# Performance work log

Measured on AMD Instinct MI355X. Metric: run time of the kernel, lower is better.

## Reference

```python
"""One inference step of a hybrid diffusion / flow-matching trunk (DEPTH post-norm layers, shared weights)
serving a context-encoding group and a denoising group.

Layer pattern: even layers = multi-scale retention (bidirectional, chunkwise) || differential attention as
parallel head groups behind one combined input projection and one output projection; odd layers = windowed
GQA with per-head sink (banded blocks) || bidirectional chunked GLA, same layout; every layer followed by a
squared-ReLU MLP. Each sub-layer: x <- LayerNorm(ALPHA * x + gate * f(x * (1 + scale) + shift)), with
(shift, scale, gate) from SiLU(cond) through a per-layer linear map (cond = c for latents, c_ctx for context).

Inputs:
  x_prompt     (BATCH, SEQ, D_MODEL)            context tokens of new requests
  x_sample     (DEC_BATCH, DEC_SEQ, D_MODEL)    noisy latent tokens (flattened grid, GRID_W columns)
  c            (DEC_BATCH, D_MODEL)             conditioning vectors of the denoising requests
  state_ret    (DEC_BATCH, N_EVEN, 2, H_RET, DK_RET, DV_RET)   final context retention states (fwd, bwd)
  cache_diff_k (DEC_BATCH, N_EVEN, H_DIFF, 2, PAST_LEN, DH_DIFF) context keys (k1, k2) of diff attention
  cache_diff_v (DEC_BATCH, N_EVEN, H_DIFF, PAST_LEN, DV_DIFF)   context values of diff attention
  cache_swa_k  (DEC_BATCH, N_ODD, KV_SWA, PAST_LEN, DH_SWA)     context keys of windowed GQA
  cache_swa_v  (DEC_BATCH, N_ODD, KV_SWA, PAST_LEN, DH_SWA)     context values of windowed GQA
  state_gla    (DEC_BATCH, N_ODD, 2, H_GLA, DK_GLA, DV_GLA)   final context GLA states (fwd, bwd)
  then the weights.
Returns (y_prompt, y_sample, state_ret, cache_diff_k, cache_diff_v, cache_swa_k, cache_swa_v, state_gla):
  y_prompt (BATCH, SEQ, D_MODEL), y_sample (DEC_BATCH, DEC_SEQ, D_MODEL), and the context tensors of group (i)
  in the layouts above with leading dim BATCH and context length SEQ.
"""
import math, functools
import jax, jax.numpy as jnp
from jax import lax
import numpy as np

D_MODEL = 1024
BATCH = 16
SEQ = 256
DEPTH = 4
DEC_BATCH = 4
DEC_SEQ = 2048
PAST_LEN = 256

GRID_W = 64
MIX_HALF = D_MODEL // 2
H_RET = 4
DV_RET = MIX_HALF // H_RET
DK_RET = DV_RET // 2
RET_CHUNK = 128
H_DIFF = 4
DV_DIFF = MIX_HALF // H_DIFF
DH_DIFF = DV_DIFF // 2
Q_BLOCK = 128
H_SWA = 8
KV_SWA = 2
SWA_GROUP = H_SWA // KV_SWA
DH_SWA = MIX_HALF // H_SWA
WINDOW = 128
SWA_BLOCK = 128
H_GLA = 4
DV_GLA = MIX_HALF // H_GLA
DK_GLA = DV_GLA // 2
GLA_RANK = 16
GLA_TAU = 16.0
GLA_CHUNK = 16
D_FF = 4 * D_MODEL
ROPE_BASE = 10000.0
N_EVEN = (DEPTH + 1) // 2
N_ODD = DEPTH // 2
ALPHA = (2 * DEPTH) ** 0.25
BETA = (8 * DEPTH) ** -0.25
EVEN_SPLITS = (H_RET * DK_RET, H_RET * DK_RET, H_RET * DV_RET, H_RET * DV_RET,
               H_DIFF * 2 * DH_DIFF, H_DIFF * 2 * DH_DIFF, H_DIFF * DV_DIFF)
ODD_SPLITS = (H_SWA * DH_SWA, KV_SWA * DH_SWA, KV_SWA * DH_SWA, H_GLA * DK_GLA, H_GLA * DK_GLA,
              H_GLA * DV_GLA, H_GLA * DV_GLA, 2 * GLA_RANK)
EVEN_IN = sum(EVEN_SPLITS)
ODD_IN = sum(ODD_SPLITS)
EVEN_OUT = H_RET * DV_RET + H_DIFF * DV_DIFF
ODD_OUT = H_SWA * DH_SWA + H_GLA * DV_GLA


def _split(t, sizes):
    return jnp.split(t, [int(i) for i in np.cumsum(sizes)[:-1]], axis=-1)


def _heads(t, n):
    B, T, _ = t.shape
    return t.reshape(B, T, n, -1).transpose(0, 2, 1, 3)


def _merge_heads(t):
    B, H, T, d = t.shape
    return t.transpose(0, 2, 1, 3).reshape(B, T, H * d)


def _diff_heads(t):
    B, T, _ = t.shape
    return t.reshape(B, T, H_DIFF, 2, DH_DIFF).transpose(0, 2, 3, 1, 4)


def _layer_norm(x, g, b, eps=1e-5):
    xf = x.astype(jnp.float32)
    mu = jnp.mean(xf, axis=-1, keepdims=True)
    var = jnp.mean(jnp.square(xf - mu), axis=-1, keepdims=True)
    y = (xf - mu) * lax.rsqrt(var + eps) * g.astype(jnp.float32) + b.astype(jnp.float32)
    return y.astype(x.dtype)


def _head_norm(t, eps=1e-5):
    tf = t.astype(jnp.float32)
    mu = jnp.mean(tf, axis=-1, keepdims=True)
    var = jnp.mean(jnp.square(tf - mu), axis=-1, keepdims=True)
    return (tf - mu) * lax.rsqrt(var + eps)


def _axial_rope(rows, dim):
    row = jnp.repeat(jnp.arange(rows), GRID_W).astype(jnp.float32)
    col = jnp.tile(jnp.arange(GRID_W), rows).astype(jnp.float32)
    half = dim // 2
    freqs = ROPE_BASE ** (-jnp.arange(0, half, 2, dtype=jnp.float32) / half)
    ar = row[:, None] * freqs
    ac = col[:, None] * freqs
    return (jnp.cos(ar), jnp.sin(ar), jnp.cos(ac), jnp.sin(ac))


def _rot_half(x, cos, sin):
    x1, x2 = jnp.split(x, 2, axis=-1)
    return jnp.concatenate([x1 * cos - x2 * sin, x2 * cos + x1 * sin], axis=-1)


def _apply_axial_rope(x, tabs):
    cr, sr, cc, sc = tabs
    xf = x.astype(jnp.float32)
    xr, xc = jnp.split(xf, 2, axis=-1)
    return jnp.concatenate([_rot_half(xr, cr, sr), _rot_half(xc, cc, sc)], axis=-1).astype(x.dtype)


def _sink_softmax(logits, sink):
    full = jnp.concatenate([logits, jnp.broadcast_to(sink, logits.shape[:-1] + (1,))], axis=-1)
    return jax.nn.softmax(full, axis=-1)[..., :-1]


def _retention_dir(q, k, v, log_gamma, s0):
    B, H, T, dk = q.shape
    dv = v.shape[-1]
    C = RET_CHUNK
    N = T // C
    qc = q.reshape(B, H, N, C, dk)
    kc = k.reshape(B, H, N, C, dk)
    vc = v.reshape(B, H, N, C, dv)
    pos = jnp.arange(C, dtype=jnp.float32)
    dist = pos[:, None] - pos[None, :]
    dmat = jnp.where(dist >= 0, jnp.exp(log_gamma[:, None, None] * jnp.maximum(dist, 0.0)), 0.0)
    scores = jnp.einsum('bhnid,bhnjd->bhnij', qc, kc) * dmat[None, :, None]
    o_intra = jnp.einsum('bhnij,bhnje->bhnie', scores, vc)
    k_w = jnp.exp(log_gamma[:, None] * (C - 1 - pos))
    u = jnp.einsum('bhnjd,hj,bhnje->bhnde', kc, k_w, vc)
    chunk_decay = jnp.exp(log_gamma * C)[None, :, None, None]

    def step(s, uu):
        return chunk_decay * s + uu, s

    s_fin, s_prev = lax.scan(step, s0, jnp.moveaxis(u, 2, 0))
    q_w = jnp.exp(log_gamma[:, None] * (pos + 1.0))
    o_inter = jnp.einsum('bhnid,hi,nbhde->bhnie', qc, q_w, s_prev)
    return (o_intra + o_inter).reshape(B, H, T, dv), s_fin


def _bidir_retention(q, k, v, log_g, s0f, s0b):
    f32 = jnp.float32
    q, k, v = q.astype(f32), k.astype(f32), v.astype(f32)
    o_f, s_f = _retention_dir(q, k, v, log_g[0], s0f.astype(f32))
    fl = lambda t: jnp.flip(t, axis=2)
    o_b, s_b = _retention_dir(fl(q), fl(k), fl(v), log_g[1], s0b.astype(f32))
    return o_f + fl(o_b), s_f, s_b


def _gla_dir(q, k, v, log_a, s0):
    B, H, T, dk = q.shape
    dv = v.shape[-1]
    C = GLA_CHUNK
    N = T // C
    qc = q.reshape(B, H, N, C, dk)
    kc = k.reshape(B, H, N, C, dk)
    vc = v.reshape(B, H, N, C, dv)
    b = jnp.cumsum(log_a.reshape(B, H, N, C, dk), axis=3)
    causal = jnp.tril(jnp.ones((C, C), dtype=bool))
    rel = jnp.where(causal[:, :, None], b[:, :, :, :, None, :] - b[:, :, :, None, :, :], -jnp.inf)
    attn = jnp.einsum('bhnid,bhnjd,bhnijd->bhnij', qc, kc, jnp.exp(rel))
    o_intra = jnp.einsum('bhnij,bhnje->bhnie', attn, vc)
    b_last = b[:, :, :, -1:, :]
    u = jnp.einsum('bhnjd,bhnje->bhnde', kc * jnp.exp(b_last - b), vc)
    decay = jnp.exp(b_last[:, :, :, 0, :])

    def step(s, xs):
        d, uu = xs
        return d[..., None] * s + uu, s

    s_fin, s_prev = lax.scan(step, s0, (jnp.moveaxis(decay, 2, 0), jnp.moveaxis(u, 2, 0)))
    o_inter = jnp.einsum('bhnid,nbhde->bhnie', qc * jnp.exp(b), s_prev)
    return (o_intra + o_inter).reshape(B, H, T, dv), s_fin


def _gla_log_gates(glr, w2, b2):
    B, T, _ = glr.shape
    z = jnp.einsum('btdr,drk->dbtk', glr.reshape(B, T, 2, GLA_RANK), w2) + b2[:, None, None, :]
    log_a = jax.nn.log_sigmoid(z.astype(jnp.float32)) / GLA_TAU
    return log_a.reshape(2, B, T, H_GLA, DK_GLA).transpose(0, 1, 3, 2, 4)


def _bidir_gla(q, k, v, log_a, s0f, s0b):
    f32 = jnp.float32
    q, k, v = q.astype(f32), k.astype(f32), v.astype(f32)
    o_f, s_f = _gla_dir(q, k, v, log_a[0], s0f.astype(f32))
    fl = lambda t: jnp.flip(t, axis=2)
    o_b, s_b = _gla_dir(fl(q), fl(k), fl(v), fl(log_a[1]), s0b.astype(f32))
    return o_f + fl(o_b), s_f, s_b


def _diff_lambda(p, lam_init):
    p = p.astype(jnp.float32)
    return jnp.exp(jnp.sum(p[0] * p[1])) - jnp.exp(jnp.sum(p[2] * p[3])) + lam_init


def _diff_core(q, k, v, lam):
    s = jnp.einsum('bhmqd,bhmkd->bhmqk', q, k).astype(jnp.float32) * DH_DIFF ** -0.5
    p = jax.nn.softmax(s, axis=-1)
    w = p[:, :, 0] - lam * p[:, :, 1]
    return jnp.einsum('bhqk,bhkd->bhqd', w.astype(v.dtype), v)


def _sink_attention_ctx(q, k, v, sink):
    B, KV, G, L, dh = q.shape
    s = jnp.einsum('bkgqd,bkld->bkgql', q, k).astype(jnp.float32) * dh ** -0.5
    p = _sink_softmax(s, sink.astype(jnp.float32).reshape(KV, G)[None, :, :, None, None])
    o = jnp.einsum('bkgql,bkld->bkgqd', p.astype(v.dtype), v)
    return o.reshape(B, KV * G, L, dh)


def _banded_sink_attention(q, k, v, k_ctx, v_ctx, sink):
    B, KV, G, T, dh = q.shape
    W = SWA_BLOCK
    NB = T // W
    L = k_ctx.shape[2]

    def band(t):
        tp = jnp.pad(t, ((0, 0), (0, 0), (W, W), (0, 0))).reshape(B, KV, NB + 2, W, dh)
        return jnp.concatenate([tp[:, :, :-2], tp[:, :, 1:-1], tp[:, :, 2:]], axis=3)

    kb, vb = band(k), band(v)
    qb = q.reshape(B, KV, G, NB, W, dh)
    scale = dh ** -0.5
    s_loc = jnp.einsum('bkgnqd,bknjd->bkgnqj', qb, kb).astype(jnp.float32) * scale
    s_ctx = jnp.einsum('bkgnqd,bkld->bkgnql', qb, k_ctx).astype(jnp.float32) * scale
    blk = jnp.arange(NB)[:, None, None]
    qpos = blk * W + jnp.arange(W)[None, :, None]
    kpos = (blk - 1) * W + jnp.arange(3 * W)[None, None, :]
    allowed = (kpos >= 0) & (kpos < T) & (jnp.abs(qpos - kpos) <= WINDOW)
    s_loc = jnp.where(allowed, s_loc, -jnp.inf)
    p = _sink_softmax(jnp.concatenate([s_ctx, s_loc], axis=-1),
                      sink.astype(jnp.float32).reshape(KV, G)[None, :, :, None, None, None])
    p = p.astype(v.dtype)
    o = (jnp.einsum('bkgnql,bkld->bkgnqd', p[..., :L], v_ctx)
         + jnp.einsum('bkgnqj,bknjd->bkgnqd', p[..., L:], vb))
    return o.reshape(B, KV * G, T, dh)


def _even_ctx(h, w_in, w_out, log_g, lam, lam_init):
    B, L, _ = h.shape
    rq, rk, rv, rg, dq, dk, dv = _split(h @ w_in, EVEN_SPLITS)
    zero = jnp.zeros((B, H_RET, DK_RET, DV_RET), jnp.float32)
    o_r, s_f, s_b = _bidir_retention(_heads(rq, H_RET), _heads(rk, H_RET) * DK_RET ** -0.5,
                                     _heads(rv, H_RET), log_g, zero, zero)
    ret = _merge_heads(_head_norm(o_r)).astype(h.dtype) * jax.nn.silu(rg)
    q2, k2, v2 = _diff_heads(dq), _diff_heads(dk), _heads(dv, H_DIFF)
    o_d = _diff_core(q2, k2, v2, lam)
    diff = _merge_heads(_head_norm(o_d)).astype(h.dtype) * (1.0 - lam_init)
    out = jnp.concatenate([ret, diff], axis=-1) @ w_out
    return out, (jnp.stack([s_f, s_b], axis=1), k2, v2)


def _even_latent(h, rope, w_in, w_out, log_g, lam, lam_init, st_ret, ck, cv):
    B, T, _ = h.shape
    rq, rk, rv, rg, dq, dk, dv = _split(h @ w_in, EVEN_SPLITS)
    o_r, _, _ = _bidir_retention(_heads(rq, H_RET), _heads(rk, H_RET) * DK_RET ** -0.5,
                                 _heads(rv, H_RET), log_g, st_ret[:, 0], st_ret[:, 1])
    ret = _merge_heads(_head_norm(o_r)).astype(h.dtype) * jax.nn.silu(rg)
    q2 = _apply_axial_rope(_diff_heads(dq), rope)
    k_all = jnp.concatenate([ck, _apply_axial_rope(_diff_heads(dk), rope)], axis=3)
    v_all = jnp.concatenate([cv, _heads(dv, H_DIFF)], axis=2)
    qb = jnp.moveaxis(q2.reshape(B, H_DIFF, 2, T // Q_BLOCK, Q_BLOCK, DH_DIFF), 3, 0)
    ob = lax.map(lambda qq: _diff_core(qq, k_all, v_all, lam), qb)
    o_d = jnp.moveaxis(ob, 0, 2).reshape(B, H_DIFF, T, DV_DIFF)
    diff = _merge_heads(_head_norm(o_d)).astype(h.dtype) * (1.0 - lam_init)
    return jnp.concatenate([ret, diff], axis=-1) @ w_out, ()


def _odd_ctx(h, w_in, w_out, sink, w2, b2):
    B, L, _ = h.shape
    sq, sk, sv, gq, gk, gv, gr, glr = _split(h @ w_in, ODD_SPLITS)
    q = _heads(sq, H_SWA).reshape(B, KV_SWA, SWA_GROUP, L, DH_SWA)
    k, v = _heads(sk, KV_SWA), _heads(sv, KV_SWA)
    swa = _merge_heads(_sink_attention_ctx(q, k, v, sink))
    zero = jnp.zeros((B, H_GLA, DK_GLA, DV_GLA), jnp.float32)
    o_g, s_f, s_b = _bidir_gla(_heads(gq, H_GLA) * DK_GLA ** -0.5, _heads(gk, H_GLA), _heads(gv, H_GLA),
                               _gla_log_gates(glr, w2, b2), zero, zero)
    gla = _merge_heads(_head_norm(o_g)).astype(h.dtype) * jax.nn.silu(gr)
    out = jnp.concatenate([swa, gla], axis=-1) @ w_out
    return out, (k, v, jnp.stack([s_f, s_b], axis=1))


def _odd_latent(h, rope, w_in, w_out, sink, w2, b2, ck, cv, st_gla):
    B, T, _ = h.shape
    sq, sk, sv, gq, gk, gv, gr, glr = _split(h @ w_in, ODD_SPLITS)
    q = _apply_axial_rope(_heads(sq, H_SWA), rope).reshape(B, KV_SWA, SWA_GROUP, T, DH_SWA)
    k = _apply_axial_rope(_heads(sk, KV_SWA), rope)
    v = _heads(sv, KV_SWA)
    swa = _merge_heads(_banded_sink_attention(q, k, v, ck, cv, sink))
    o_g, _, _ = _bidir_gla(_heads(gq, H_GLA) * DK_GLA ** -0.5, _heads(gk, H_GLA), _heads(gv, H_GLA),
                           _gla_log_gates(glr, w2, b2), st_gla[:, 0], st_gla[:, 1])
    gla = _merge_heads(_head_norm(o_g)).astype(h.dtype) * jax.nn.silu(gr)
    return jnp.concatenate([swa, gla], axis=-1) @ w_out, ()


def _block(x, mod, mixer, g, b, w1, w2):
    sh1, sc1, gt1, sh2, sc2, gt2 = jnp.split(mod, 6, axis=-1)
    mix, aux = mixer(x * (1 + sc1) + sh1)
    x = _layer_norm(ALPHA * x + gt1 * mix, g[0], b[0])
    hf = x * (1 + sc2) + sh2
    ff = jnp.square(jax.nn.relu(hf @ w1)) @ w2
    x = _layer_norm(ALPHA * x + gt2 * ff, g[1], b[1])
    return x, aux


def setup_inputs(seed: int = 0) -> dict:
    key = jax.random.key(seed)
    ks = jax.random.split(key, 26)
    f32 = jnp.float32
    nrm = lambda k, shape, s: jax.random.normal(k, shape, f32) * s
    D, L = D_MODEL, PAST_LEN
    ret_base = jnp.asarray(np.log(-np.log1p(-(2.0 ** (-5.0 - np.arange(H_RET)))))).astype(f32)
    return {
        'x_prompt': nrm(ks[0], (BATCH, SEQ, D), 1.0),
        'x_sample': nrm(ks[1], (DEC_BATCH, DEC_SEQ, D), 1.0),
        'c': nrm(ks[2], (DEC_BATCH, D), 1.0),
        'state_ret': nrm(ks[3], (DEC_BATCH, N_EVEN, 2, H_RET, DK_RET, DV_RET), 0.5),
        'cache_diff_k': nrm(ks[4], (DEC_BATCH, N_EVEN, H_DIFF, 2, L, DH_DIFF), 1.0),
        'cache_diff_v': nrm(ks[5], (DEC_BATCH, N_EVEN, H_DIFF, L, DV_DIFF), 1.0),
        'cache_swa_k': nrm(ks[6], (DEC_BATCH, N_ODD, KV_SWA, L, DH_SWA), 1.0),
        'cache_swa_v': nrm(ks[7], (DEC_BATCH, N_ODD, KV_SWA, L, DH_SWA), 1.0),
        'state_gla': nrm(ks[8], (DEC_BATCH, N_ODD, 2, H_GLA, DK_GLA, DV_GLA), 0.5),
        'c_ctx': nrm(ks[9], (D,), 1.0),
        'w_mod': nrm(ks[10], (DEPTH, D, 6 * D), 0.5 * D ** -0.5),
        'b_mod': nrm(ks[11], (DEPTH, 6 * D), 0.02),
        'ln_g': 1.0 + nrm(ks[12], (DEPTH, 2, D), 0.02),
        'ln_b': nrm(ks[13], (DEPTH, 2, D), 0.02),
        'w_in_even': nrm(ks[14], (N_EVEN, D, EVEN_IN), D ** -0.5),
        'w_out_even': nrm(ks[15], (N_EVEN, EVEN_OUT, D), BETA * EVEN_OUT ** -0.5),
        'ret_decay': ret_base[None, None, :] + nrm(ks[16], (N_EVEN, 2, H_RET), 0.05),
        'diff_lam': nrm(ks[17], (N_EVEN, 4, DH_DIFF), 0.1),
        'w_in_odd': nrm(ks[18], (N_ODD, D, ODD_IN), D ** -0.5),
        'w_out_odd': nrm(ks[19], (N_ODD, ODD_OUT, D), BETA * ODD_OUT ** -0.5),
        'swa_sink': nrm(ks[20], (N_ODD, H_SWA), 0.5),
        'gla_w2': nrm(ks[21], (N_ODD, 2, GLA_RANK, H_GLA * DK_GLA), GLA_RANK ** -0.5),
        'gla_b': nrm(ks[22], (N_ODD, 2, H_GLA * DK_GLA), 0.1),
        'w_ff1': nrm(ks[23], (DEPTH, D, D_FF), D ** -0.5),
        'w_ff2': nrm(ks[24], (DEPTH, D_FF, D), BETA * D_FF ** -0.5),
    }


def reference(x_prompt, x_sample, c, state_ret, cache_diff_k, cache_diff_v, cache_swa_k, cache_swa_v,
              state_gla, c_ctx, w_mod, b_mod, ln_g, ln_b, w_in_even, w_out_even, ret_decay, diff_lam,
              w_in_odd, w_out_odd, swa_sink, gla_w2, gla_b, w_ff1, w_ff2):
    T = x_sample.shape[1]
    rows = T // GRID_W
    rope_diff = _axial_rope(rows, DH_DIFF)
    rope_swa = _axial_rope(rows, DH_SWA)
    mod_ctx = jnp.einsum('d,lde->le', jax.nn.silu(c_ctx), w_mod) + b_mod
    mod_lat = jnp.einsum('bd,lde->lbe', jax.nn.silu(c), w_mod) + b_mod[:, None, :]
    xp, xs = x_prompt, x_sample
    new_ret, new_dk, new_dv, new_sk, new_sv, new_gla = [], [], [], [], [], []
    for l in range(DEPTH):
        mc = mod_ctx[l][None, None, :]
        ml = mod_lat[l][:, None, :]
        if l % 2 == 0:
            e = l // 2
            log_g = -jnp.exp(ret_decay[e].astype(jnp.float32))
            lam_init = 0.8 - 0.6 * math.exp(-0.3 * l)
            lam = _diff_lambda(diff_lam[e], lam_init)
            ctx_mix = functools.partial(_even_ctx, w_in=w_in_even[e], w_out=w_out_even[e], log_g=log_g,
                                        lam=lam, lam_init=lam_init)
            xp, (s_r, k_c, v_c) = _block(xp, mc, ctx_mix, ln_g[l], ln_b[l], w_ff1[l], w_ff2[l])
            new_ret.append(s_r)
            new_dk.append(k_c)
            new_dv.append(v_c)
            lat_mix = functools.partial(_even_latent, rope=rope_diff, w_in=w_in_even[e], w_out=w_out_even[e],
                                        log_g=log_g, lam=lam, lam_init=lam_init, st_ret=state_ret[:, e],
                                        ck=cache_diff_k[:, e], cv=cache_diff_v[:, e])
            xs, _ = _block(xs, ml, lat_mix, ln_g[l], ln_b[l], w_ff1[l], w_ff2[l])
        else:
            o = l // 2
            ctx_mix = functools.partial(_odd_ctx, w_in=w_in_odd[o], w_out=w_out_odd[o], sink=swa_sink[o],
                                        w2=gla_w2[o], b2=gla_b[o])
            xp, (k_c, v_c, s_g) = _block(xp, mc, ctx_mix, ln_g[l], ln_b[l], w_ff1[l], w_ff2[l])
            new_sk.append(k_c)
            new_sv.append(v_c)
            new_gla.append(s_g)
            lat_mix = functools.partial(_odd_latent, rope=rope_swa, w_in=w_in_odd[o], w_out=w_out_odd[o],
                                        sink=swa_sink[o], w2=gla_w2[o], b2=gla_b[o], ck=cache_swa_k[:, o],
                                        cv=cache_swa_v[:, o], st_gla=state_gla[:, o])
            xs, _ = _block(xs, ml, lat_mix, ln_g[l], ln_b[l], w_ff1[l], w_ff2[l])
    state_ret_new = jnp.stack(new_ret, axis=1)
    cache_diff_k_new = jnp.stack(new_dk, axis=1)
    cache_diff_v_new = jnp.stack(new_dv, axis=1)
    cache_swa_k_new = jnp.stack(new_sk, axis=1)
    cache_swa_v_new = jnp.stack(new_sv, axis=1)
    state_gla_new = jnp.stack(new_gla, axis=1)
    return (xp, xs, state_ret_new, cache_diff_k_new, cache_diff_v_new, cache_swa_k_new, cache_swa_v_new, state_gla_new)
```

## Files before the change

### kernel.hip

```cpp
#include <hip/hip_runtime.h>
#include <hip/hip_cooperative_groups.h>
#include <cstdio>
namespace cg = cooperative_groups;

typedef unsigned short u16;
typedef __bf16 b16x8 __attribute__((ext_vector_type(8)));
typedef __bf16 b16x2 __attribute__((ext_vector_type(2)));
typedef float f32x16 __attribute__((ext_vector_type(16)));
typedef float f32x4 __attribute__((ext_vector_type(4)));
typedef float f32x2 __attribute__((ext_vector_type(2)));
typedef unsigned u32x4 __attribute__((ext_vector_type(4)));
typedef unsigned u32x2 __attribute__((ext_vector_type(2)));

#define DI __device__ __forceinline__
#define MFMA(a, b, c) __builtin_amdgcn_mfma_f32_32x32x16_bf16((a), (b), (c), 0, 0, 0)

#ifndef ONE_LAUNCH
#define ONE_LAUNCH 1
#endif

constexpr int D = 1024, FF = 4096, MC = 4096, MTOK = 12288, LDP = 3072;
constexpr int NPH = 38;
constexpr float ALPHA = 1.681792830507429f;
constexpr float LOG2E = 1.4426950408889634f;

constexpr size_t WS_WT_IN_E = 0;
constexpr size_t WS_WT_OUT_E = WS_WT_IN_E + (size_t)2 * 3072 * 1024 * 2;
constexpr size_t WS_WT_IN_O = WS_WT_OUT_E + (size_t)2 * 1024 * 1024 * 2;
constexpr size_t WS_WT_OUT_O = WS_WT_IN_O + (size_t)2 * 2432 * 1024 * 2;
constexpr size_t WS_WT_FF1 = WS_WT_OUT_O + (size_t)2 * 1024 * 1024 * 2;
constexpr size_t WS_WT_FF2 = WS_WT_FF1 + (size_t)4 * 4096 * 1024 * 2;
constexpr size_t WS_CK_DIFF = WS_WT_FF2 + (size_t)4 * 4096 * 1024 * 2;
constexpr size_t WS_CVT_DIFF = WS_CK_DIFF + (size_t)4 * 2 * 4 * 2 * 256 * 64 * 2;
constexpr size_t WS_CK_SWA = WS_CVT_DIFF + (size_t)4 * 2 * 4 * 128 * 256 * 2;
constexpr size_t WS_CVT_SWA = WS_CK_SWA + (size_t)4 * 2 * 2 * 256 * 64 * 2;
constexpr size_t WS_MOD = WS_CVT_SWA + (size_t)4 * 2 * 2 * 64 * 256 * 2;
constexpr size_t WS_ROPE = WS_MOD + (size_t)4 * 5 * 6144 * 4;
constexpr size_t WS_H = WS_ROPE + (size_t)2048 * 32 * 2 * 4;
constexpr size_t WS_PROJ = WS_H + (size_t)MTOK * 1024 * 2;
constexpr size_t WS_PROJT = WS_PROJ + (size_t)MTOK * LDP * 2;
constexpr size_t WS_FFH = WS_PROJ;
constexpr size_t WS_LIN_U = WS_PROJT + (size_t)1280 * MTOK * 2;
constexpr size_t WS_LIN_S = WS_LIN_U + (size_t)1536 * 8192 * 4;
constexpr size_t WS_LIN_DEC = WS_LIN_S + (size_t)1536 * 8192 * 2;
constexpr size_t WS_BAR = WS_LIN_DEC + (size_t)1536 * 64 * 4;
constexpr size_t WS_END = WS_BAR + 16384;
static_assert(WS_PROJ + (size_t)MTOK * FF * 2 <= WS_LIN_U, "FFH alias overflow");

constexpr size_t OUT_X = 0;
constexpr size_t OUT_STATE_RET = 12582912;
constexpr size_t OUT_DIFF_K = 14680064;
constexpr size_t OUT_DIFF_V = 18874368;
constexpr size_t OUT_SWA_K = 23068672;
constexpr size_t OUT_SWA_V = 24117248;
constexpr size_t OUT_STATE_GLA = 25165824;

struct Params {
  const float *x_prompt, *x_sample, *c, *state_ret, *cache_diff_k, *cache_diff_v, *cache_swa_k, *cache_swa_v, *state_gla, *c_ctx,
      *w_mod, *b_mod, *ln_g, *ln_b, *w_in_even, *w_out_even, *ret_decay, *diff_lam, *w_in_odd, *w_out_odd, *swa_sink, *gla_w2,
      *gla_b, *w_ff1, *w_ff2;
  float* out;
  char* ws;
  int ph_lo, ph_hi;
};

DI int tid_() { int t = threadIdx.x; asm volatile("" : "+v"(t)); return t; }
DI int bid_() { int b = blockIdx.x; asm volatile("" : "+s"(b)); return b; }
DI unsigned pk2(float a, float b) {
  b16x2 v = __builtin_convertvector((f32x2){a, b}, b16x2);
  return __builtin_bit_cast(unsigned, v);
}
DI float bflo(unsigned u) { return __uint_as_float(u << 16); }
DI float bfhi(unsigned u) { return __uint_as_float(u & 0xffff0000u); }
DI float bf2f(u16 h) { return __uint_as_float(((unsigned)h) << 16); }
DI b16x8 as_b8(u32x4 v) { return __builtin_bit_cast(b16x8, v); }
DI float siluf(float x) { return x / (1.f + __expf(-x)); }
DI int mod_index(int row) { return row < MC ? 0 : 1 + ((row - MC) >> 11); }
DI u32x4 scale8(u32x4 raw, const float* f) {
  u32x4 o;
#pragma unroll
  for (int i = 0; i < 4; ++i) o[i] = pk2(bflo(raw[i]) * f[2 * i], bfhi(raw[i]) * f[2 * i + 1]);
  return o;
}

enum { EPI_PROJ = 0, EPI_RESID = 1, EPI_RELU2 = 2 };

DI int tr_row(bool even, int col) {
  if (even) {
    if (col >= 256 && col < 1024) return col - 256;
    if (col >= 2560 && col < 3072) return col - 2560 + 768;
    return -1;
  }
  if (col >= 640 && col < 768) return col - 640;
  if (col >= 1024 && col < 1792) return col - 1024 + 128;
  return -1;
}

template <int EPI>
DI void gemm_phase(const Params& p, int layer, const u16* __restrict__ A, int lda, const u16* __restrict__ Bt, int K, int tilesN,
                   int goff, char* lds) {
  u16* As = (u16*)lds;
  u16* Bs = As + 2 * 128 * 72;
  const int t = tid_(), l = t & 63, w = t >> 6, wm = w >> 1, wn = w & 1, c = l & 31, hf = l >> 5;
  const int lrow = t >> 3, lch = t & 7;
  const int nk = K >> 6;
  const int ntiles = (MTOK / 128) * tilesN;
  const bool even = (layer & 1) == 0;
  const int eo = layer >> 1;
  float* X = p.out + OUT_X;
  for (int tile = bid_(); tile < ntiles; tile += gridDim.x) {
    const int tm = tile / tilesN, tn = tile - tm * tilesN;
    const u16* Ag = A + (size_t)(tm * 128 + lrow) * lda + lch * 8;
    const u16* Bg = Bt + (size_t)(tn * 128 + lrow) * K + lch * 8;
    f32x16 acc[2][2];
#pragma unroll
    for (int i = 0; i < 2; ++i)
#pragma unroll
      for (int j = 0; j < 2; ++j)
#pragma unroll
        for (int r = 0; r < 16; ++r) acc[i][j][r] = 0.f;
    u32x4 ra[4], rb[4];
#pragma unroll
    for (int i = 0; i < 4; ++i) {
      ra[i] = *(const u32x4*)(Ag + (size_t)i * 32 * lda);
      rb[i] = *(const u32x4*)(Bg + (size_t)i * 32 * K);
    }
#pragma unroll
    for (int i = 0; i < 4; ++i) {
      *(u32x4*)(As + (lrow + 32 * i) * 72 + lch * 8) = ra[i];
      *(u32x4*)(Bs + (lrow + 32 * i) * 72 + lch * 8) = rb[i];
    }
    __syncthreads();
    for (int kt = 0; kt < nk; ++kt) {
      const int cur = kt & 1;
      if (kt + 1 < nk) {
#pragma unroll
        for (int i = 0; i < 4; ++i) {
          ra[i] = *(const u32x4*)(Ag + (size_t)i * 32 * lda + (kt + 1) * 64);
          rb[i] = *(const u32x4*)(Bg + (size_t)i * 32 * K + (kt + 1) * 64);
        }
      }
      const u16* ab = As + cur * 128 * 72 + (wm * 64 + c) * 72 + hf * 8;
      const u16* bb = Bs + cur * 128 * 72 + (wn * 64 + c) * 72 + hf * 8;
#pragma unroll
      for (int ks = 0; ks < 4; ++ks) {
        b16x8 a0 = *(const b16x8*)(ab + ks * 16);
        b16x8 a1 = *(const b16x8*)(ab + 32 * 72 + ks * 16);
        b16x8 b0 = *(const b16x8*)(bb + ks * 16);
        b16x8 b1 = *(const b16x8*)(bb + 32 * 72 + ks * 16);
        acc[0][0] = MFMA(a0, b0, acc[0][0]);
        acc[0][1] = MFMA(a0, b1, acc[0][1]);
        acc[1][0] = MFMA(a1, b0, acc[1][0]);
        acc[1][1] = MFMA(a1, b1, acc[1][1]);
      }
      if (kt + 1 < nk) {
        const int nx = cur ^ 1;
#pragma unroll
        for (int i = 0; i < 4; ++i) {
          *(u32x4*)(As + nx * 128 * 72 + (lrow + 32 * i) * 72 + lch * 8) = ra[i];
          *(u32x4*)(Bs + nx * 128 * 72 + (lrow + 32 * i) * 72 + lch * 8) = rb[i];
        }
      }
      __syncthreads();
    }
    const int rowt = tm * 128;
    if (EPI == EPI_RESID) {
      const float* gate = (const float*)(p.ws + WS_MOD) + (size_t)(layer * 5 + mod_index(rowt)) * 6144 + goff;
#pragma unroll
      for (int mt = 0; mt < 2; ++mt)
#pragma unroll
        for (int nt = 0; nt < 2; ++nt) {
          const int col = tn * 128 + wn * 64 + nt * 32 + c;
          const float g = gate[col];
#pragma unroll
          for (int r = 0; r < 16; ++r) {
            const int row = rowt + wm * 64 + mt * 32 + 8 * (r >> 2) + 4 * hf + (r & 3);
            float* px = X + (size_t)row * D + col;
            *px = ALPHA * (*px) + g * acc[mt][nt][r];
          }
        }
    } else if (EPI == EPI_RELU2) {
      u16* FFH = (u16*)(p.ws + WS_FFH);
#pragma unroll
      for (int mt = 0; mt < 2; ++mt)
#pragma unroll
        for (int nt = 0; nt < 2; ++nt) {
          const int col = tn * 128 + wn * 64 + nt * 32 + c;
#pragma unroll
          for (int r = 0; r < 16; ++r) {
            const int row = rowt + wm * 64 + mt * 32 + 8 * (r >> 2) + 4 * hf + (r & 3);
            float v = fmaxf(acc[mt][nt][r], 0.f);
            FFH[(size_t)row * FF + col] = (u16)(pk2(v * v, 0.f) & 0xffffu);
          }
        }
    } else {
      u16* PROJ = (u16*)(p.ws + WS_PROJ);
      u16* PROJT = (u16*)(p.ws + WS_PROJT);
      const f32x2* ROPE = (const f32x2*)(p.ws + WS_ROPE);
      const bool latent = rowt >= MC;
#pragma unroll
      for (int mt = 0; mt < 2; ++mt)
#pragma unroll
        for (int nt = 0; nt < 2; ++nt) {
          const int colb = tn * 128 + wn * 64 + nt * 32;
          const int col = colb + c;
          const int rowb = rowt + wm * 64 + mt * 32;
          float v[16];
#pragma unroll
          for (int r = 0; r < 16; ++r) v[r] = acc[mt][nt][r];
          const bool rope = latent && (even ? (colb >= 1536 && colb < 2560) : (colb < 640));
          if (rope) {
#pragma unroll
            for (int r = 0; r < 16; ++r) {
              const int row = rowb + 8 * (r >> 2) + 4 * hf + (r & 3);
              const int tpos = (row - MC) & 2047;
              const float partner = __shfl_xor(v[r], 16);
              const f32x2 cs = ROPE[tpos * 32 + nt * 16 + (c & 15)];
              v[r] = (c & 16) ? (v[r] * cs[0] + partner * cs[1]) : (v[r] * cs[0] - partner * cs[1]);
            }
          }
#pragma unroll
          for (int r = 0; r < 16; ++r) {
            const int row = rowb + 8 * (r >> 2) + 4 * hf + (r & 3);
            PROJ[(size_t)row * LDP + col] = (u16)(pk2(v[r], 0.f) & 0xffffu);
          }
          const int trb = tr_row(even, colb);
          if (trb >= 0) {
#pragma unroll
            for (int g = 0; g < 4; ++g) {
              u32x2 pv;
              pv[0] = pk2(v[4 * g], v[4 * g + 1]);
              pv[1] = pk2(v[4 * g + 2], v[4 * g + 3]);
              *(u32x2*)(PROJT + (size_t)(trb + c) * MTOK + rowb + 8 * g + 4 * hf) = pv;
            }
          }
          if (!latent) {
            float* dst = nullptr;
            int ldt = 64;
            const int b = rowb >> 8;
            if (even) {
              if (colb >= 2048 && colb < 2560) {
                const int j = col - 2048;
                dst = p.out + OUT_DIFF_K + ((size_t)((b * 2 + eo) * 8 + (j >> 6)) * 256) * 64 + (j & 63);
              } else if (colb >= 2560) {
                const int j = col - 2560;
                dst = p.out + OUT_DIFF_V + ((size_t)((b * 2 + eo) * 4 + (j >> 7)) * 256) * 128 + (j & 127);
                ldt = 128;
              }
            } else {
              if (colb >= 512 && colb < 640) {
                const int j = col - 512;
                dst = p.out + OUT_SWA_K + ((size_t)((b * 2 + eo) * 2 + (j >> 6)) * 256) * 64 + (j & 63);
              } else if (colb >= 640 && colb < 768) {
                const int j = col - 640;
                dst = p.out + OUT_SWA_V + ((size_t)((b * 2 + eo) * 2 + (j >> 6)) * 256) * 64 + (j & 63);
              }
            }
            if (dst) {
#pragma unroll
              for (int r = 0; r < 16; ++r) {
                const int tt = (rowb & 255) + 8 * (r >> 2) + 4 * hf + (r & 3);
                dst[(size_t)tt * ldt] = v[r];
              }
            }
          }
        }
    }
  }
}

struct KSeg {
  const u16* k0;
  const u16* k1;
  int ldk;
  const u16* vt;
  int ldv;
  int ntiles;
  int kpos0;
  int masked;
};

template <int DV, int NMAP>
DI void attn_gload(const KSeg& s, int j, int t, u32x4 (&rk)[NMAP * 2], u32x4 (&rv)[DV / 32]) {
#pragma unroll
  for (int i = 0; i < 2; ++i) {
    const int idx = t + 256 * i, row = idx >> 3, ch = idx & 7;
    rk[i] = *(const u32x4*)(s.k0 + (size_t)(j * 64 + row) * s.ldk + ch * 8);
    if (NMAP == 2) rk[2 + i] = *(const u32x4*)(s.k1 + (size_t)(j * 64 + row) * s.ldk + ch * 8);
  }
#pragma unroll
  for (int i = 0; i < DV / 32; ++i) {
    const int idx = t + 256 * i, row = idx >> 3, ch = idx & 7;
    rv[i] = *(const u32x4*)(s.vt + (size_t)row * s.ldv + j * 64 + ch * 8);
  }
}

template <int DV, bool DIFF>
DI void attn_item(const u16* q0, const u16* q1, int ldq, const KSeg& sA, const KSeg& sB, int qpos0, float sinkv, bool has_sink,
                  float lam, float outscale, u16* outp, char* lds) {
  constexpr int NMAP = DIFF ? 2 : 1;
  constexpr int NDT = DV / 32;
  u16* Ks = (u16*)lds;
  u16* Vs = Ks + NMAP * 64 * 72;
  float* Ex = (float*)lds;
  const int t = tid_(), l = t & 63, w = t >> 6, c = l & 31, hf = l >> 5;
  const int map = DIFF ? (w >> 1) : 0;
  const int qt = DIFF ? (w & 1) : w;
  const u16* qp = (map ? q1 : q0) + (size_t)(qt * 32 + c) * ldq + hf * 8;
  b16x8 qf[4];
#pragma unroll
  for (int ks = 0; ks < 4; ++ks) qf[ks] = *(const b16x8*)(qp + ks * 16);
  f32x16 O[NDT];
#pragma unroll
  for (int d = 0; d < NDT; ++d)
#pragma unroll
    for (int r = 0; r < 16; ++r) O[d][r] = 0.f;
  float m_run, l_run;
  if (has_sink) {
    m_run = sinkv * LOG2E;
    l_run = hf == 0 ? 1.f : 0.f;
  } else {
    m_run = -INFINITY;
    l_run = 0.f;
  }
  const float SC = 0.125f * LOG2E;
  const int ntot = sA.ntiles + sB.ntiles;
  u32x4 rk[NMAP * 2], rv[NDT];
  if (sA.ntiles > 0) attn_gload<DV, NMAP>(sA, 0, t, rk, rv);
  else attn_gload<DV, NMAP>(sB, 0, t, rk, rv);
  const int qpos = qpos0 + qt * 32 + c;
  for (int it = 0; it < ntot; ++it) {
    __syncthreads();
#pragma unroll
    for (int i = 0; i < 2; ++i) {
      const int idx = t + 256 * i, row = idx >> 3, ch = idx & 7;
      *(u32x4*)(Ks + row * 72 + ch * 8) = rk[i];
      if (NMAP == 2) *(u32x4*)(Ks + (64 + row) * 72 + ch * 8) = rk[2 + i];
    }
#pragma unroll
    for (int i = 0; i < NDT; ++i) {
      const int idx = t + 256 * i, row = idx >> 3, ch = idx & 7;
      *(u32x4*)(Vs + row * 72 + ch * 8) = rv[i];
    }
    __syncthreads();
    if (it + 1 < ntot) {
      const int nx = it + 1;
      if (nx < sA.ntiles) attn_gload<DV, NMAP>(sA, nx, t, rk, rv);
      else attn_gload<DV, NMAP>(sB, nx - sA.ntiles, t, rk, rv);
    }
    const bool inA = it < sA.ntiles;
    const int masked = inA ? sA.masked : sB.masked;
    const int kbase = inA ? (sA.kpos0 + it * 64) : (sB.kpos0 + (it - sA.ntiles) * 64);
    f32x16 s0, s1;
#pragma unroll
    for (int r = 0; r < 16; ++r) { s0[r] = 0.f; s1[r] = 0.f; }
    const u16* kb = Ks + map * 64 * 72 + c * 72 + hf * 8;
#pragma unroll
    for (int ks = 0; ks < 4; ++ks) {
      b16x8 a0 = *(const b16x8*)(kb + ks * 16);
      b16x8 a1 = *(const b16x8*)(kb + 32 * 72 + ks * 16);
      s0 = MFMA(a0, qf[ks], s0);
      s1 = MFMA(a1, qf[ks], s1);
    }
    float mx = -INFINITY;
#pragma unroll
    for (int r = 0; r < 16; ++r) {
      float v0 = s0[r] * SC, v1 = s1[r] * SC;
      if (!DIFF && masked) {
        const int d0 = qpos - (kbase + 8 * (r >> 2) + 4 * hf + (r & 3));
        const int d1 = d0 - 32;
        if (d0 > 128 || d0 < -128) v0 = -INFINITY;
        if (d1 > 128 || d1 < -128) v1 = -INFINITY;
      }
      s0[r] = v0;
      s1[r] = v1;
      mx = fmaxf(mx, fmaxf(v0, v1));
    }
    mx = fmaxf(mx, __shfl_xor(mx, 32));
    const float m_new = fmaxf(m_run, mx);
    const float alpha = __builtin_amdgcn_exp2f(m_run - m_new);
    m_run = m_new;
    float rs = 0.f;
#pragma unroll
    for (int r = 0; r < 16; ++r) {
      s0[r] = __builtin_amdgcn_exp2f(s0[r] - m_new);
      s1[r] = __builtin_amdgcn_exp2f(s1[r] - m_new);
      rs += s0[r] + s1[r];
    }
    l_run = l_run * alpha + rs;
#pragma unroll
    for (int d = 0; d < NDT; ++d)
#pragma unroll
      for (int r = 0; r < 16; ++r) O[d][r] *= alpha;
#pragma unroll
    for (int mt = 0; mt < 2; ++mt) {
#pragma unroll
      for (int u = 0; u < 2; ++u) {
        u32x4 pr;
#pragma unroll
        for (int i = 0; i < 4; ++i)
          pr[i] = mt == 0 ? pk2(s0[8 * u + 2 * i], s0[8 * u + 2 * i + 1]) : pk2(s1[8 * u + 2 * i], s1[8 * u + 2 * i + 1]);
        const b16x8 pb = as_b8(pr);
#pragma unroll
        for (int d = 0; d < NDT; ++d) {
          const u16* vb = Vs + (d * 32 + c) * 72 + mt * 32 + 16 * u + 4 * hf;
          const u32x2 lo = *(const u32x2*)vb;
          const u32x2 hi = *(const u32x2*)(vb + 8);
          u32x4 av;
          av[0] = lo[0]; av[1] = lo[1]; av[2] = hi[0]; av[3] = hi[1];
          O[d] = MFMA(as_b8(av), pb, O[d]);
        }
      }
    }
  }
  const float ltot = l_run + __shfl_xor(l_run, 32);
  const float inv = 1.f / ltot;
#pragma unroll
  for (int d = 0; d < NDT; ++d)
#pragma unroll
    for (int r = 0; r < 16; ++r) O[d][r] *= inv;
  if (!DIFF) {
#pragma unroll
    for (int d = 0; d < NDT; ++d)
#pragma unroll
      for (int g = 0; g < 4; ++g) {
        u32x2 pv;
        pv[0] = pk2(O[d][4 * g], O[d][4 * g + 1]);
        pv[1] = pk2(O[d][4 * g + 2], O[d][4 * g + 3]);
        *(u32x2*)(outp + (size_t)(qt * 32 + c) * D + d * 32 + 8 * g + 4 * hf) = pv;
      }
  } else {
    __syncthreads();
    if (map == 1) {
#pragma unroll
      for (int d = 0; d < NDT; ++d)
#pragma unroll
        for (int g = 0; g < 4; ++g) {
          f32x4 v = {O[d][4 * g], O[d][4 * g + 1], O[d][4 * g + 2], O[d][4 * g + 3]};
          *(f32x4*)(Ex + (qt * 32 + c) * (DV + 4) + d * 32 + 8 * g + 4 * hf) = v;
        }
    }
    __syncthreads();
    if (map == 0) {
      float sum = 0.f;
#pragma unroll
      for (int d = 0; d < NDT; ++d)
#pragma unroll
        for (int g = 0; g < 4; ++g) {
          const f32x4 v = *(const f32x4*)(Ex + (qt * 32 + c) * (DV + 4) + d * 32 + 8 * g + 4 * hf);
#pragma unroll
          for (int i = 0; i < 4; ++i) {
            O[d][4 * g + i] -= lam * v[i];
            sum += O[d][4 * g + i];
          }
        }
      sum += __shfl_xor(sum, 32);
      const float mean = sum * (1.f / DV);
      float sq = 0.f;
#pragma unroll
      for (int d = 0; d < NDT; ++d)
#pragma unroll
        for (int r = 0; r < 16; ++r) {
          const float dlt = O[d][r] - mean;
          sq += dlt * dlt;
        }
      sq += __shfl_xor(sq, 32);
      const float rstd = rsqrtf(sq * (1.f / DV) + 1e-5f) * outscale;
#pragma unroll
      for (int d = 0; d < NDT; ++d)
#pragma unroll
        for (int g = 0; g < 4; ++g) {
          u32x2 pv;
          pv[0] = pk2((O[d][4 * g] - mean) * rstd, (O[d][4 * g + 1] - mean) * rstd);
          pv[1] = pk2((O[d][4 * g + 2] - mean) * rstd, (O[d][4 * g + 3] - mean) * rstd);
          *(u32x2*)(outp + (size_t)(qt * 32 + c) * D + d * 32 + 8 * g + 4 * hf) = pv;
        }
    }
  }
}

struct LinCfg {
  int qcol, kcol, ktb, vtb, gcol, mixcol;
  float qscale, kscale;
  bool gla;
};
DI LinCfg lin_cfg(bool even) {
  LinCfg c;
  if (even) { c.qcol = 0; c.kcol = 256; c.ktb = 0; c.vtb = 256; c.gcol = 1024; c.mixcol = 0; c.qscale = 1.f; c.kscale = 0.125f; c.gla = false; }
  else { c.qcol = 768; c.kcol = 1024; c.ktb = 128; c.vtb = 384; c.gcol = 1792; c.mixcol = 512; c.qscale = 0.125f; c.kscale = 1.f; c.gla = true; }
  return c;
}

DI void fill_B(const Params& p, int layer, int tok0, int h, int dir, float* Bl, float* scr) {
  const int t = tid_();
  const bool even = (layer & 1) == 0;
  const int eo = layer >> 1;
  __syncthreads();
  if (even) {
    const float lg = -__expf(p.ret_decay[(eo * 2 + dir) * 4 + h]);
    for (int idx = t; idx < 4096; idx += 256) {
      const int j = idx >> 6, dd = idx & 63;
      Bl[j * 65 + dd] = (float)(dir ? (64 - j) : (j + 1)) * lg;
    }
    __syncthreads();
    return;
  }
  const u16* glr = (const u16*)(p.ws + WS_PROJ) + (size_t)tok0 * LDP + 2304 + dir * 16;
  for (int idx = t; idx < 1024; idx += 256) scr[idx] = bf2f(glr[(size_t)(idx >> 4) * LDP + (idx & 15)]);
  __syncthreads();
  {
    const int dd = t & 63, jq = t >> 6;
    const float* w2 = p.gla_w2 + (size_t)((eo * 2 + dir) * 16) * 256 + h * 64 + dd;
    float wv[16];
#pragma unroll
    for (int r = 0; r < 16; ++r) wv[r] = w2[r * 256];
    const float bb = p.gla_b[(eo * 2 + dir) * 256 + h * 64 + dd];
#pragma unroll 4
    for (int jj = 0; jj < 16; ++jj) {
      const int j = jq * 16 + jj;
      float z = bb;
#pragma unroll
      for (int r = 0; r < 16; ++r) z += scr[j * 16 + r] * wv[r];
      const float ls = fminf(z, 0.f) - log1pf(__expf(-fabsf(z)));
      Bl[j * 65 + dd] = ls * (1.f / 16.f);
    }
  }
  __syncthreads();
  if (t < 64) {
    float run = 0.f;
    if (!dir) {
      for (int j = 0; j < 64; ++j) { run += Bl[j * 65 + t]; Bl[j * 65 + t] = run; }
    } else {
      for (int j = 63; j >= 0; --j) { run += Bl[j * 65 + t]; Bl[j * 65 + t] = run; }
    }
  }
  __syncthreads();
}

DI void lin_g1_item(const Params& p, int layer, int item, char* lds) {
  float* Bl = (float*)lds;
  float* scr = Bl + 64 * 65;
  const int t = tid_(), l = t & 63, w = t >> 6, c = l & 31, hf = l >> 5;
  const int dir = item & 1, h = (item >> 1) & 3, cgi = item >> 3;
  const int tok0 = cgi * 64;
  const LinCfg cf = lin_cfg((layer & 1) == 0);
  fill_B(p, layer, tok0, h, dir, Bl, scr);
  const u16* PROJT = (const u16*)(p.ws + WS_PROJT);
  f32x16 acc[2];
#pragma unroll
  for (int i = 0; i < 2; ++i)
#pragma unroll
    for (int r = 0; r < 16; ++r) acc[i][r] = 0.f;
  const int brow = dir ? 0 : 63;
#pragma unroll
  for (int ks = 0; ks < 4; ++ks) {
    const int tk = ks * 16 + hf * 8;
    const b16x8 a = *(const b16x8*)(PROJT + (size_t)(cf.vtb + h * 128 + w * 32 + c) * MTOK + tok0 + tk);
#pragma unroll
    for (int nt = 0; nt < 2; ++nt) {
      const int dd = nt * 32 + c;
      const u32x4 raw = *(const u32x4*)(PROJT + (size_t)(cf.ktb + h * 64 + dd) * MTOK + tok0 + tk);
      const float btot = Bl[brow * 65 + dd];
      float f[8];
#pragma unroll
      for (int j = 0; j < 8; ++j) f[j] = __expf(btot - Bl[(tk + j) * 65 + dd]) * cf.kscale;
      acc[nt] = MFMA(a, as_b8(scale8(raw, f)), acc[nt]);
    }
  }
  float* U = (float*)(p.ws + WS_LIN_U) + (size_t)item * 8192;
#pragma unroll
  for (int nt = 0; nt < 2; ++nt)
#pragma unroll
    for (int r = 0; r < 16; ++r) U[(w * 32 + 8 * (r >> 2) + 4 * hf + (r & 3)) * 64 + nt * 32 + c] = acc[nt][r];
  if (t < 64) ((float*)(p.ws + WS_LIN_DEC))[(size_t)item * 64 + t] = __expf(Bl[brow * 65 + t]);
}

DI void lin_scan_item(const Params& p, int layer, int item) {
  const int t = tid_();
  const int unit = item >> 5, slab = item & 31;
  const int s = unit < 32 ? 16 + (unit >> 3) : ((unit - 32) >> 3);
  const int h = (unit >> 1) & 3, dir = unit & 1;
  const bool even = (layer & 1) == 0;
  const int eo = layer >> 1;
  const int elem = slab * 256 + t, dv = elem >> 6, dd = elem & 63;
  const int N = s < 16 ? 4 : 32;
  const int cg0 = s < 16 ? s * 4 : 64 + (s - 16) * 32;
  float S = 0.f;
  if (s >= 16) {
    const float* st = even ? p.state_ret : p.state_gla;
    S = st[((size_t)((((s - 16) * 2 + eo) * 2 + dir) * 4 + h) * 64 + dd) * 128 + dv];
  }
  const float* U = (const float*)(p.ws + WS_LIN_U);
  const float* DEC = (const float*)(p.ws + WS_LIN_DEC);
  u16* SP = (u16*)(p.ws + WS_LIN_S);
  for (int step = 0; step < N; ++step) {
    const int n = dir ? N - 1 - step : step;
    const size_t it = (size_t)((cg0 + n) * 4 + h) * 2 + dir;
    SP[it * 8192 + elem] = (u16)(pk2(S, 0.f) & 0xffffu);
    S = DEC[it * 64 + dd] * S + U[it * 8192 + elem];
  }
  if (s < 16) {
    float* o = p.out + (even ? OUT_STATE_RET : OUT_STATE_GLA);
    o[((size_t)(((s * 2 + eo) * 2 + dir) * 4 + h) * 64 + dd) * 128 + dv] = S;
  }
}

DI void lin_g3_item(const Params& p, int layer, int item, char* lds) {
  float* Bl = (float*)lds;
  float* scr = Bl + 64 * 65;
  float* red = scr + 1024;
  const int t = tid_(), l = t & 63, w = t >> 6, c = l & 31, hf = l >> 5;
  const int h = item & 3, cgi = item >> 2;
  const int tok0 = cgi * 64;
  const int tt = w & 1, dh = w >> 1;
  const LinCfg cf = lin_cfg((layer & 1) == 0);
  const u16* PROJ = (const u16*)(p.ws + WS_PROJ);
  const u16* PROJT = (const u16*)(p.ws + WS_PROJT);
  const u16* SP = (const u16*)(p.ws + WS_LIN_S);
  f32x16 O[2];
#pragma unroll
  for (int i = 0; i < 2; ++i)
#pragma unroll
    for (int r = 0; r < 16; ++r) O[i][r] = 0.f;
  const int tl = tt * 32 + c;
#pragma unroll 1
  for (int dir = 0; dir < 2; ++dir) {
    fill_B(p, layer, tok0, h, dir, Bl, scr);
    const size_t it = (size_t)(cgi * 4 + h) * 2 + dir;
    f32x16 P[2];
#pragma unroll
    for (int i = 0; i < 2; ++i)
#pragma unroll
      for (int r = 0; r < 16; ++r) P[i][r] = 0.f;
    u32x4 qs[4];
#pragma unroll
    for (int ks = 0; ks < 4; ++ks) {
      const int dd0 = ks * 16 + hf * 8;
      const u32x4 rawq = *(const u32x4*)(PROJ + (size_t)(tok0 + tl) * LDP + cf.qcol + h * 64 + dd0);
      float bm[8], f1[8], f2[8];
#pragma unroll
      for (int j = 0; j < 8; ++j) {
        bm[j] = Bl[32 * 65 + dd0 + j];
        const float bq = Bl[tl * 65 + dd0 + j];
        f1[j] = __expf(bq) * cf.qscale;
        f2[j] = __expf(bq - bm[j]) * cf.qscale;
      }
      qs[ks] = scale8(rawq, f1);
      const b16x8 qtl = as_b8(scale8(rawq, f2));
#pragma unroll
      for (int mt = 0; mt < 2; ++mt) {
        const int sI = mt * 32 + c;
        const u32x4 rawk = *(const u32x4*)(PROJ + (size_t)(tok0 + sI) * LDP + cf.kcol + h * 64 + dd0);
        float fk[8];
#pragma unroll
        for (int j = 0; j < 8; ++j) fk[j] = __expf(bm[j] - Bl[sI * 65 + dd0 + j]) * cf.kscale;
        P[mt] = MFMA(as_b8(scale8(rawk, fk)), qtl, P[mt]);
      }
    }
#pragma unroll
    for (int mt = 0; mt < 2; ++mt)
#pragma unroll
      for (int r = 0; r < 16; ++r) {
        const int sI = mt * 32 + 8 * (r >> 2) + 4 * hf + (r & 3);
        const bool valid = dir ? (sI >= tl) : (sI <= tl);
        P[mt][r] = valid ? P[mt][r] : 0.f;
      }
#pragma unroll
    for (int mt = 0; mt < 2; ++mt)
#pragma unroll
      for (int u = 0; u < 2; ++u) {
        u32x4 pr;
#pragma unroll
        for (int i = 0; i < 4; ++i) pr[i] = pk2(P[mt][8 * u + 2 * i], P[mt][8 * u + 2 * i + 1]);
        const b16x8 pb = as_b8(pr);
#pragma unroll
        for (int dt = 0; dt < 2; ++dt) {
          const u16* vp = PROJT + (size_t)(cf.vtb + h * 128 + dh * 64 + dt * 32 + c) * MTOK + tok0 + mt * 32 + 16 * u + 4 * hf;
          const u32x2 lo = *(const u32x2*)vp;
          const u32x2 hi = *(const u32x2*)(vp + 8);
          u32x4 av;
          av[0] = lo[0]; av[1] = lo[1]; av[2] = hi[0]; av[3] = hi[1];
          O[dt] = MFMA(as_b8(av), pb, O[dt]);
        }
      }
#pragma unroll
    for (int ks = 0; ks < 4; ++ks)
#pragma unroll
      for (int dt = 0; dt < 2; ++dt) {
        const b16x8 a = *(const b16x8*)(SP + it * 8192 + (size_t)(dh * 64 + dt * 32 + c) * 64 + ks * 16 + hf * 8);
        O[dt] = MFMA(a, as_b8(qs[ks]), O[dt]);
      }
  }
  float sum = 0.f;
#pragma unroll
  for (int dt = 0; dt < 2; ++dt)
#pragma unroll
    for (int r = 0; r < 16; ++r) sum += O[dt][r];
  sum += __shfl_xor(sum, 32);
  __syncthreads();
  if (hf == 0) red[w * 32 + c] = sum;
  __syncthreads();
  const float mean = (red[w * 32 + c] + red[(w ^ 2) * 32 + c]) * (1.f / 128.f);
  float sq = 0.f;
#pragma unroll
  for (int dt = 0; dt < 2; ++dt)
#pragma unroll
    for (int r = 0; r < 16; ++r) {
      const float d = O[dt][r] - mean;
      sq += d * d;
    }
  sq += __shfl_xor(sq, 32);
  if (hf == 0) red[128 + w * 32 + c] = sq;
  __syncthreads();
  const float rstd = rsqrtf((red[128 + w * 32 + c] + red[128 + (w ^ 2) * 32 + c]) * (1.f / 128.f) + 1e-5f);
  u16* MIX = (u16*)(p.ws + WS_H);
#pragma unroll
  for (int dt = 0; dt < 2; ++dt)
#pragma unroll
    for (int g = 0; g < 4; ++g) {
      const int dvi = dh * 64 + dt * 32 + 8 * g + 4 * hf;
      const u32x2 gr = *(const u32x2*)(PROJ + (size_t)(tok0 + tl) * LDP + cf.gcol + h * 128 + dvi);
      const float g0 = siluf(bflo(gr[0])), g1 = siluf(bfhi(gr[0])), g2 = siluf(bflo(gr[1])), g3 = siluf(bfhi(gr[1]));
      u32x2 pv;
      pv[0] = pk2((O[dt][4 * g] - mean) * rstd * g0, (O[dt][4 * g + 1] - mean) * rstd * g1);
      pv[1] = pk2((O[dt][4 * g + 2] - mean) * rstd * g2, (O[dt][4 * g + 3] - mean) * rstd * g3);
      *(u32x2*)(MIX + (size_t)(tok0 + tl) * D + cf.mixcol + h * 128 + dvi) = pv;
    }
}

DI void mix_phase(const Params& p, int layer, char* lds) {
  const bool even = (layer & 1) == 0;
  const int eo = layer >> 1;
  const u16* PROJ = (const u16*)(p.ws + WS_PROJ);
  const u16* PROJT = (const u16*)(p.ws + WS_PROJT);
  u16* MIX = (u16*)(p.ws + WS_H);
  float lam = 0.f, lam_init = 0.f;
  if (even) {
    lam_init = layer == 0 ? 0.2f : 0.47071301834358414f;
    const float* dl = p.diff_lam + eo * 256;
    float s1 = 0.f, s2 = 0.f;
    for (int i = 0; i < 64; ++i) { s1 += dl[i] * dl[64 + i]; s2 += dl[128 + i] * dl[192 + i]; }
    lam = __expf(s1) - __expf(s2) + lam_init;
  }
  const int nitems = 512 + 256 + 1536;
  if (even) {
    for (int item = bid_(); item < nitems; item += gridDim.x) {
      if (item >= 768) { lin_g1_item(p, layer, item - 768, lds); continue; }
      KSeg sA, sB;
      sB.k0 = sB.k1 = sB.vt = nullptr; sB.ldk = sB.ldv = 0; sB.ntiles = 0; sB.kpos0 = 0; sB.masked = 0;
      sA = sB;
      const bool lat = item < 512;
      const int i2 = lat ? item : item - 512;
      const int b = lat ? (i2 >> 7) : (i2 >> 4), h = lat ? ((i2 >> 5) & 3) : ((i2 >> 2) & 3), qb = lat ? (i2 & 31) : (i2 & 3);
      const size_t row0 = lat ? MC + (size_t)b * 2048 : (size_t)b * 256;
      KSeg own;
      own.k0 = PROJ + row0 * LDP + 2048 + h * 128; own.k1 = own.k0 + 64; own.ldk = LDP;
      own.vt = PROJT + (size_t)(768 + h * 128) * MTOK + row0; own.ldv = MTOK; own.ntiles = lat ? 32 : 4; own.kpos0 = 0; own.masked = 0;
      if (lat) {
        const u16* ck = (const u16*)(p.ws + WS_CK_DIFF) + (size_t)(((b * 2 + eo) * 4 + h) * 2) * 256 * 64;
        sA.k0 = ck; sA.k1 = ck + 256 * 64; sA.ldk = 64;
        sA.vt = (const u16*)(p.ws + WS_CVT_DIFF) + (size_t)((b * 2 + eo) * 4 + h) * 128 * 256; sA.ldv = 256; sA.ntiles = 4;
        sB = own;
      } else {
        sA = own;
      }
      const u16* q0 = PROJ + (row0 + qb * 64) * LDP + 1536 + h * 128;
      attn_item<128, true>(q0, q0 + 64, LDP, sA, sB, 0, 0.f, false, lam, 1.f - lam_init,
                           MIX + (row0 + qb * 64) * D + 512 + h * 128, lds);
    }
  } else {
    for (int item = bid_(); item < nitems; item += gridDim.x) {
      if (item >= 768) { lin_g1_item(p, layer, item - 768, lds); continue; }
      KSeg sA, sB;
      sB.k0 = sB.k1 = sB.vt = nullptr; sB.ldk = sB.ldv = 0; sB.ntiles = 0; sB.kpos0 = 0; sB.masked = 0;
      sA = sB;
      const bool lat = item < 512;
      const int i2 = lat ? item : item - 512;
      const int b = lat ? (i2 >> 7) : (i2 >> 4), h = lat ? ((i2 >> 4) & 7) : ((i2 >> 1) & 7), qb = lat ? (i2 & 15) : (i2 & 1);
      const int kv = h >> 2;
      const size_t row0 = lat ? MC + (size_t)b * 2048 : (size_t)b * 256;
      const int ks = lat ? max(0, qb * 128 - 128) : 0, ke = lat ? min(2048, qb * 128 + 256) : 256;
      KSeg own;
      own.k0 = own.k1 = PROJ + (row0 + ks) * LDP + 512 + kv * 64; own.ldk = LDP;
      own.vt = PROJT + (size_t)(kv * 64) * MTOK + row0 + ks; own.ldv = MTOK; own.ntiles = (ke - ks) >> 6; own.kpos0 = ks; own.masked = lat ? 1 : 0;
      if (lat) {
        sA.k0 = sA.k1 = (const u16*)(p.ws + WS_CK_SWA) + (size_t)((b * 2 + eo) * 2 + kv) * 256 * 64; sA.ldk = 64;
        sA.vt = (const u16*)(p.ws + WS_CVT_SWA) + (size_t)((b * 2 + eo) * 2 + kv) * 64 * 256; sA.ldv = 256; sA.ntiles = 4;
        sB = own;
      } else {
        sA = own;
      }
      const u16* q0 = PROJ + (row0 + qb * 128) * LDP + h * 64;
      attn_item<64, false>(q0, q0, LDP, sA, sB, qb * 128, p.swa_sink[eo * 8 + h], true, 0.f, 1.f,
                           MIX + (row0 + qb * 128) * D + h * 64, lds);
    }
  }
}

DI void ln_phase(const Params& p, int mode, const float* g, const float* b, int hlayer, int shoff, int scoff) {
  const int t = tid_(), l = t & 63, w = t >> 6;
  float* X = p.out + OUT_X;
  u16* H = (u16*)(p.ws + WS_H);
  const float* MOD = (const float*)(p.ws + WS_MOD);
  for (int row = bid_() * 4 + w; row < MTOK; row += gridDim.x * 4) {
    f32x4 v[4];
    if (mode == 1) {
      const float* src = row < MC ? p.x_prompt + (size_t)row * D : p.x_sample + (size_t)(row - MC) * D;
#pragma unroll
      for (int i = 0; i < 4; ++i) v[i] = *(const f32x4*)(src + i * 256 + l * 4);
    } else {
#pragma unroll
      for (int i = 0; i < 4; ++i) v[i] = *(const f32x4*)(X + (size_t)row * D + i * 256 + l * 4);
      float s = 0.f;
#pragma unroll
      for (int i = 0; i < 4; ++i) s += v[i][0] + v[i][1] + v[i][2] + v[i][3];
#pragma unroll
      for (int o = 32; o >= 1; o >>= 1) s += __shfl_xor(s, o);
      const float mean = s * (1.f / D);
      float q = 0.f;
#pragma unroll
      for (int i = 0; i < 4; ++i)
#pragma unroll
        for (int j = 0; j < 4; ++j) { const float d = v[i][j] - mean; q += d * d; }
#pragma unroll
      for (int o = 32; o >= 1; o >>= 1) q += __shfl_xor(q, o);
      const float rstd = rsqrtf(q * (1.f / D) + 1e-5f);
#pragma unroll
      for (int i = 0; i < 4; ++i) {
        const f32x4 gg = *(const f32x4*)(g + i * 256 + l * 4);
        const f32x4 bb = *(const f32x4*)(b + i * 256 + l * 4);
#pragma unroll
        for (int j = 0; j < 4; ++j) v[i][j] = (v[i][j] - mean) * rstd * gg[j] + bb[j];
      }
    }
#pragma unroll
    for (int i = 0; i < 4; ++i) *(f32x4*)(X + (size_t)row * D + i * 256 + l * 4) = v[i];
    if (hlayer >= 0) {
      const float* mp = MOD + (size_t)(hlayer * 5 + mod_index(row)) * 6144;
#pragma unroll
      for (int i = 0; i < 4; ++i) {
        const f32x4 sh = *(const f32x4*)(mp + shoff + i * 256 + l * 4);
        const f32x4 sc = *(const f32x4*)(mp + scoff + i * 256 + l * 4);
        u32x2 pv;
        pv[0] = pk2(v[i][0] * (1.f + sc[0]) + sh[0], v[i][1] * (1.f + sc[1]) + sh[1]);
        pv[1] = pk2(v[i][2] * (1.f + sc[2]) + sh[2], v[i][3] * (1.f + sc[3]) + sh[3]);
        *(u32x2*)(H + (size_t)row * D + i * 256 + l * 4) = pv;
      }
    }
  }
}

DI void prep_transpose_tile(const float* __restrict__ src, int K, int N, u16* __restrict__ dst, int tk, int tn, float* tile) {
  const int t = tid_();
  __syncthreads();
#pragma unroll
  for (int i = 0; i < 2; ++i) {
    const int row = (t >> 3) + 32 * i, c4 = (t & 7) * 4;
    const f32x4 v = *(const f32x4*)(src + (size_t)(tk * 64 + row) * N + tn * 32 + c4);
    tile[row * 33 + c4 + 0] = v[0];
    tile[row * 33 + c4 + 1] = v[1];
    tile[row * 33 + c4 + 2] = v[2];
    tile[row * 33 + c4 + 3] = v[3];
  }
  __syncthreads();
  const int n = t >> 3, kc = (t & 7) * 8;
  u32x4 o;
#pragma unroll
  for (int i = 0; i < 4; ++i) o[i] = pk2(tile[(kc + 2 * i) * 33 + n], tile[(kc + 2 * i + 1) * 33 + n]);
  *(u32x4*)(dst + (size_t)(tn * 32 + n) * K + tk * 64 + kc) = o;
}

DI void prep_mod_item(const Params& p, int item, char* lds) {
  float* sv = (float*)lds;
  float* red = sv + 5 * 1024;
  const int t = tid_();
  const int layer = item / 96, c0 = (item % 96) * 64;
  __syncthreads();
  for (int idx = t; idx < 5 * 1024; idx += 256) {
    const int m = idx >> 10, k = idx & 1023;
    const float x = m == 0 ? p.c_ctx[k] : p.c[(m - 1) * 1024 + k];
    sv[idx] = siluf(x);
  }
  __syncthreads();
  const int c4 = t & 15, kg = t >> 4;
  float acc[5][4];
#pragma unroll
  for (int m = 0; m < 5; ++m)
#pragma unroll
    for (int j = 0; j < 4; ++j) acc[m][j] = 0.f;
  const float* wp = p.w_mod + (size_t)layer * 1024 * 6144 + c0 + c4 * 4;
#pragma unroll 4
  for (int k = kg; k < 1024; k += 16) {
    const f32x4 wv = *(const f32x4*)(wp + (size_t)k * 6144);
#pragma unroll
    for (int m = 0; m < 5; ++m) {
      const float s = sv[m * 1024 + k];
#pragma unroll
      for (int j = 0; j < 4; ++j) acc[m][j] += s * wv[j];
    }
  }
#pragma unroll
  for (int m = 0; m < 5; ++m)
#pragma unroll
    for (int j = 0; j < 4; ++j) red[(kg * 5 + m) * 64 + c4 * 4 + j] = acc[m][j];
  __syncthreads();
  float* MOD = (float*)(p.ws + WS_MOD);
  for (int idx = t; idx < 320; idx += 256) {
    const int m = idx >> 6, cc = idx & 63;
    float s = p.b_mod[layer * 6144 + c0 + cc];
    for (int q = 0; q < 16; ++q) s += red[(q * 5 + m) * 64 + cc];
    MOD[(size_t)(layer * 5 + m) * 6144 + c0 + cc] = s;
  }
}

DI void prep_phase(const Params& p, char* lds) {
  const int t = tid_();
  constexpr int N_MOD = 384, N_TR = 24480, N_CK = 640, N_ROPE = 32;
  for (int item = bid_(); item < N_MOD + N_TR + N_CK + N_ROPE; item += gridDim.x) {
    if (item < N_MOD) {
      prep_mod_item(p, item, lds);
    } else if (item < N_MOD + N_TR) {
      int i = item - N_MOD;
      const float* src; u16* dst; int K, N, per; size_t sstride, dstride;
      if (i < 3072) { src = p.w_in_even; dst = (u16*)(p.ws + WS_WT_IN_E); K = 1024; N = 3072; per = 1536; sstride = (size_t)1024 * 3072; dstride = sstride; }
      else if (i < 4096) { i -= 3072; src = p.w_out_even; dst = (u16*)(p.ws + WS_WT_OUT_E); K = 1024; N = 1024; per = 512; sstride = (size_t)1024 * 1024; dstride = sstride; }
      else if (i < 6432) { i -= 4096; src = p.w_in_odd; dst = (u16*)(p.ws + WS_WT_IN_O); K = 1024; N = 2336; per = 1168; sstride = (size_t)1024 * 2336; dstride = (size_t)2432 * 1024; }
      else if (i < 7456) { i -= 6432; src = p.w_out_odd; dst = (u16*)(p.ws + WS_WT_OUT_O); K = 1024; N = 1024; per = 512; sstride = (size_t)1024 * 1024; dstride = sstride; }
      else if (i < 15648) { i -= 7456; src = p.w_ff1; dst = (u16*)(p.ws + WS_WT_FF1); K = 1024; N = 4096; per = 2048; sstride = (size_t)1024 * 4096; dstride = sstride; }
      else if (i < 23840) { i -= 15648; src = p.w_ff2; dst = (u16*)(p.ws + WS_WT_FF2); K = 4096; N = 1024; per = 2048; sstride = (size_t)1024 * 4096; dstride = sstride; }
      else if (i < 24352) { i -= 23840; src = p.cache_diff_v; dst = (u16*)(p.ws + WS_CVT_DIFF); K = 256; N = 128; per = 16; sstride = (size_t)256 * 128; dstride = sstride; }
      else { i -= 24352; src = p.cache_swa_v; dst = (u16*)(p.ws + WS_CVT_SWA); K = 256; N = 64; per = 8; sstride = (size_t)256 * 64; dstride = sstride; }
      const int mat = i / per, r = i - mat * per;
      const int ntn = N >> 5;
      const int tk = r / ntn, tn = r - tk * ntn;
      prep_transpose_tile(src + mat * sstride, K, N, dst + mat * dstride, tk, tn, (float*)lds);
    } else if (item < N_MOD + N_TR + N_CK) {
      const int i = item - N_MOD - N_TR;
      const float* src; u16* dst; int j;
      if (i < 512) { src = p.cache_diff_k; dst = (u16*)(p.ws + WS_CK_DIFF); j = i; }
      else { src = p.cache_swa_k; dst = (u16*)(p.ws + WS_CK_SWA); j = i - 512; }
      const size_t off = (size_t)j * 2048 + t * 8;
      const f32x4 a = *(const f32x4*)(src + off), b = *(const f32x4*)(src + off + 4);
      u32x4 o;
      o[0] = pk2(a[0], a[1]); o[1] = pk2(a[2], a[3]); o[2] = pk2(b[0], b[1]); o[3] = pk2(b[2], b[3]);
      *(u32x4*)(dst + off) = o;
    } else {
      const int i = item - N_MOD - N_TR - N_CK;
      f32x2* ROPE = (f32x2*)(p.ws + WS_ROPE);
      for (int q = 0; q < 8; ++q) {
        const int idx = i * 2048 + q * 256 + t;
        const int tp = idx >> 5, j = idx & 31;
        const float fr = powf(10000.f, -(float)(j & 15) * (1.f / 16.f));
        const float ang = (float)(j < 16 ? (tp >> 6) : (tp & 63)) * fr;
        float sn, cs;
        sincosf(ang, &sn, &cs);
        f32x2 o = {cs, sn};
        ROPE[idx] = o;
      }
    }
  }
}


#define XB_TMO      128
#define XB_XCNT(j)  (256  + 64 * (j))
#define XB_XSUB(j)  (1280 + 64 * (j))
#define XB_XGEN(j)  (2304 + 64 * (j))
#define XB_TOP      3328
#define XB_TOPGEN   3392
#define XCD_BAR_WORDS 3456
#define XB_SPIN_CAP (1u << 22)
#define LAS __attribute__((address_space(3)))
DI unsigned xb_ld(unsigned* p) { return __hip_atomic_load(p, __ATOMIC_RELAXED, __HIP_MEMORY_SCOPE_AGENT); }
DI unsigned xb_add(unsigned* p, unsigned v) { return __hip_atomic_fetch_add(p, v, __ATOMIC_RELAXED, __HIP_MEMORY_SCOPE_AGENT); }
DI unsigned xb_xcc_id() { return (unsigned)__builtin_amdgcn_s_getreg((3 << 11) | 20) & 0xFu; }
#define XB_SPIN(cond, bar) do { unsigned _sp = 0; while (cond) { __builtin_amdgcn_s_sleep(1); \
    if ((++_sp & 255u) == 0u) { if (xb_ld(&(bar)[XB_TMO])) break; if (_sp > XB_SPIN_CAP) { atomicAdd(&(bar)[XB_TMO], 1u); break; } } } } while (0)
struct XcdBarrier { unsigned* bar; unsigned x; volatile LAS unsigned* st; };
DI XcdBarrier xcd_barrier_post(unsigned* bar, volatile LAS unsigned* st) {
  XcdBarrier b; b.bar = bar; b.x = xb_xcc_id(); b.st = st;
  if (threadIdx.x == 0) (void)xb_add(&bar[XB_XCNT(b.x)], 1u);
  return b;
}
DI void xcd_barrier_complete(unsigned* bar, unsigned x, unsigned& nloc, unsigned& nx) {
  const unsigned G = gridDim.x * gridDim.y * gridDim.z;
  unsigned sum, cnt, mine, sp = 0u;
  for (;;) {
    sum = 0u; cnt = 0u; mine = 0u;
#pragma unroll
    for (unsigned j = 0; j < 16; ++j) { const unsigned c = xb_ld(&bar[XB_XCNT(j)]); sum += c; cnt += (c > 0u) ? 1u : 0u; mine = (j == x) ? c : mine; }
    if (sum == G) break;
    __builtin_amdgcn_s_sleep(1);
    if ((++sp & 255u) == 0u) { if (xb_ld(&bar[XB_TMO])) break; if (sp > XB_SPIN_CAP) { atomicAdd(&bar[XB_TMO], 1u); break; } }
  }
  nloc = mine > 0u ? mine : 1u; nx = cnt > 0u ? cnt : 1u;
}
DI void xcd_barrier(const XcdBarrier& b) {
  asm volatile("s_waitcnt vmcnt(0)" ::: "memory");
  __syncthreads();
  if (threadIdx.x == 0) {
    unsigned* bar = b.bar;
    __builtin_amdgcn_s_waitcnt(0);
    unsigned nloc = b.st[0], nx = b.st[1];
    if (nloc == 0u) { xcd_barrier_complete(bar, b.x, nloc, nx); b.st[0] = nloc; b.st[1] = nx; }
    const unsigned old = xb_add(&bar[XB_XSUB(b.x)], 1u);
    const unsigned gen = old / nloc;
    if (old + 1u == (gen + 1u) * nloc) {
      __builtin_amdgcn_fence(__ATOMIC_RELEASE, "agent");
      asm volatile("s_waitcnt vmcnt(0)" ::: "memory");
      const unsigned og = xb_add(&bar[XB_TOP], 1u);
      const unsigned tg = og / nx;
      if (og + 1u == (tg + 1u) * nx) xb_add(&bar[XB_TOPGEN], 1u);
      else XB_SPIN(xb_ld(&bar[XB_TOPGEN]) == tg, bar);
      __builtin_amdgcn_fence(__ATOMIC_ACQUIRE, "agent");
      xb_add(&bar[XB_XGEN(b.x)], 1u);
      asm volatile("s_waitcnt vmcnt(0)" ::: "memory");
    } else {
      XB_SPIN(xb_ld(&bar[XB_XGEN(b.x)]) == gen, bar);
      __builtin_amdgcn_fence(__ATOMIC_ACQUIRE, "agent");
      asm volatile("s_waitcnt vmcnt(0)" ::: "memory");
    }
  }
  __syncthreads();
}

#ifndef PH_MASK
#define PH_MASK 0xfff
#endif
DI void run_phase(const Params& p0, int ph, char* lds) {
  Params p = p0;
  asm volatile("" : "+s"(p.ws), "+s"(p.out));
  if (ph == 0) { if (PH_MASK & 0x200) prep_phase(p, lds); return; }
  if (ph == 1) { if (PH_MASK & 0x400) ln_phase(p, 1, nullptr, nullptr, 0, 0, 1024); return; }
  const int layer = (ph - 2) / 9, sub = (ph - 2) % 9;
  const bool even = (layer & 1) == 0;
  const int eo = layer >> 1;
  const u16* H = (const u16*)(p.ws + WS_H);
  if (!((PH_MASK >> sub) & 1)) return;
  switch (sub) {
    case 0:
      if (even) gemm_phase<EPI_PROJ>(p, layer, H, D, (const u16*)(p.ws + WS_WT_IN_E) + (size_t)eo * 3072 * 1024, 1024, 24, 0, lds);
      else gemm_phase<EPI_PROJ>(p, layer, H, D, (const u16*)(p.ws + WS_WT_IN_O) + (size_t)eo * 2432 * 1024, 1024, 19, 0, lds);
      break;
    case 1: mix_phase(p, layer, lds); break;
    case 2:
      for (int item = bid_(); item < 5120; item += gridDim.x) lin_scan_item(p, layer, item);
      break;
    case 3:
      for (int item = bid_(); item < 768; item += gridDim.x) lin_g3_item(p, layer, item, lds);
      break;
    case 4:
      gemm_phase<EPI_RESID>(p, layer, H, D, (const u16*)(p.ws + (even ? WS_WT_OUT_E : WS_WT_OUT_O)) + (size_t)eo * 1024 * 1024, 1024, 8, 2048, lds);
      break;
    case 5: ln_phase(p, 0, p.ln_g + (layer * 2) * 1024, p.ln_b + (layer * 2) * 1024, layer, 3072, 4096); break;
    case 6:
      gemm_phase<EPI_RELU2>(p, layer, H, D, (const u16*)(p.ws + WS_WT_FF1) + (size_t)layer * 4096 * 1024, 1024, 32, 0, lds);
      break;
    case 7:
      gemm_phase<EPI_RESID>(p, layer, (const u16*)(p.ws + WS_FFH), FF, (const u16*)(p.ws + WS_WT_FF2) + (size_t)layer * 4096 * 1024, 4096, 8, 5120, lds);
      break;
    case 8: ln_phase(p, 0, p.ln_g + (layer * 2 + 1) * 1024, p.ln_b + (layer * 2 + 1) * 1024, layer < 3 ? layer + 1 : -1, 0, 1024); break;
  }
}

__global__ void __launch_bounds__(256, 2) mega_kernel(Params p) {
  __shared__ __attribute__((aligned(16))) char lds[73728];
  __shared__ uint4 xb_words;
  cg::grid_group grid = cg::this_grid();
  if (threadIdx.x == 0) xb_words = make_uint4(0u, 0u, 0u, 0u);
  __syncthreads();
  XcdBarrier bar = xcd_barrier_post((unsigned*)(p.ws + WS_BAR), (volatile LAS unsigned*)&xb_words);
  for (int ph = p.ph_lo; ph < p.ph_hi; ++ph) {
    run_phase(p, ph, lds);
    if (ph + 1 < p.ph_hi) {
      if (p.ph_lo < 0) grid.sync();
      xcd_barrier(bar);
    }
  }
}

extern "C" void kernel_launch(void* const* d_in, const int* in_sizes, int n_in, void* d_out, int out_size, void* d_ws, size_t ws_size,
                              hipStream_t stream) {
  static int grid_blocks = 0;
  if (!grid_blocks) {
    int dev = 0, cus = 0, per_cu = 0;
    hipGetDevice(&dev);
    hipDeviceGetAttribute(&cus, hipDeviceAttributeMultiprocessorCount, dev);
    hipOccupancyMaxActiveBlocksPerMultiprocessor(&per_cu, mega_kernel, 256, 0);
    if (per_cu < 1) per_cu = 1;
    if (per_cu > 2) per_cu = 2;
    grid_blocks = cus * per_cu;
    if (ws_size < WS_END) fprintf(stderr, "kernel_launch: workspace too small: %zu < %zu\n", ws_size, (size_t)WS_END);
  }
  Params p{};
  const float** pp = (const float**)&p;
  for (int i = 0; i < 25; ++i) pp[i] = (const float*)d_in[i];
  p.out = (float*)d_out;
  p.ws = (char*)d_ws;
#if ONE_LAUNCH
  (void)hipMemsetAsync((char*)d_ws + WS_BAR, 0, 16384, stream);
  p.ph_lo = 0;
  p.ph_hi = NPH;
  void* args[] = {&p};
  hipError_t e = hipLaunchCooperativeKernel((void*)mega_kernel, dim3(grid_blocks), dim3(256), args, 0, stream);
  if (e != hipSuccess) fprintf(stderr, "cooperative launch failed: %s (grid %d)\n", hipGetErrorString(e), grid_blocks);
#else
  for (int ph = 0; ph < NPH; ++ph) {
    p.ph_lo = ph;
    p.ph_hi = ph + 1;
    hipLaunchKernelGGL(mega_kernel, dim3(grid_blocks), dim3(256), 0, stream, p);
  }
#endif
}
```

Measured before the change: 3.868 ms.

## Rewrite GEMM phases as 256x256 tiles with direct-to-LDS loads in 512-thread blocks

Replaces the 128x128 register-staged GEMM with a 256x256 tile kernel driven by 8 waves. It loads global data straight into LDS with global_load_lds, uses a swizzled LDS layout, 16x16x32 MFMAs, wave priority hints and an XCD-grouped tile order. The mega kernel becomes one 512-thread block per CU, and non-GEMM phases treat each half as a virtual 256-thread block with its own LDS slice. The aim is more data reuse per tile and vectorized epilogue stores, at the cost of fewer, larger tiles, which can hurt load balance. The windowed-attention key range is also clamped to a fixed 384-token span.

```diff
diff --git a/kernel.hip b/kernel.hip
--- a/kernel.hip
+++ b/kernel.hip
@@ -27,7 +27,7 @@
 constexpr size_t WS_WT_IN_E = 0;
 constexpr size_t WS_WT_OUT_E = WS_WT_IN_E + (size_t)2 * 3072 * 1024 * 2;
 constexpr size_t WS_WT_IN_O = WS_WT_OUT_E + (size_t)2 * 1024 * 1024 * 2;
-constexpr size_t WS_WT_OUT_O = WS_WT_IN_O + (size_t)2 * 2432 * 1024 * 2;
+constexpr size_t WS_WT_OUT_O = WS_WT_IN_O + (size_t)2 * 2560 * 1024 * 2;
 constexpr size_t WS_WT_FF1 = WS_WT_OUT_O + (size_t)2 * 1024 * 1024 * 2;
 constexpr size_t WS_WT_FF2 = WS_WT_FF1 + (size_t)4 * 4096 * 1024 * 2;
 constexpr size_t WS_CK_DIFF = WS_WT_FF2 + (size_t)4 * 4096 * 1024 * 2;
@@ -64,8 +64,12 @@
   int ph_lo, ph_hi;
 };
 
-DI int tid_() { int t = threadIdx.x; asm volatile("" : "+v"(t)); return t; }
-DI int bid_() { int b = blockIdx.x; asm volatile("" : "+s"(b)); return b; }
+DI int tid_() { int t = threadIdx.x & 255; asm volatile("" : "+v"(t)); return t; }
+DI int vb_() { return __builtin_amdgcn_readfirstlane((int)(threadIdx.x >> 8)); }
+DI int bid_() { int b = blockIdx.x * 2 + vb_(); asm volatile("" : "+s"(b)); return b; }
+DI int gsz_() { return gridDim.x * 2; }
+DI int rtid_() { int t = threadIdx.x; asm volatile("" : "+v"(t)); return t; }
+DI int rbid_() { int b = blockIdx.x; asm volatile("" : "+s"(b)); return b; }
 DI unsigned pk2(float a, float b) {
   b16x2 v = __builtin_convertvector((f32x2){a, b}, b16x2);
   return __builtin_bit_cast(unsigned, v);
@@ -96,177 +100,240 @@
   return -1;
 }
 
+#define LAS __attribute__((address_space(3)))
+typedef short s16x8 __attribute__((ext_vector_type(8)));
+constexpr int G_BM = 256, G_BK = 64, G_HALF = 128, G_HTB = G_HALF * G_BK * 2;
+DI int lds_byte(int r, int c) { const int st = (r >> 4) * 2 + (c >> 5), rr = r & 15, cc = c & 31, ob = rr * 64 + cc * 2; return st * 1024 + (ob ^ (((ob >> 9) & 1) << 5)); }
+DI void stage_rc(int b, int& R, int& C) { const int st = b / 1024, sb = b % 1024, swz = sb ^ (((sb >> 9) & 1) << 5); R = (st >> 1) * 16 + swz / 64; C = (st & 1) * 32 + (swz % 64) / 2; }
+DI int perm32(int rho) { const int n = rho >> 4, i = rho & 15; return 8 * (i >> 2) + 4 * n + (i & 3); }
+struct Unit { int pm, pn; };
+DI bool unit_next(int i, int c, int G, int nM, int nN, Unit& u) {
+  const int nwg = nM * nN;
+  const int L = i * G + c;
+  if (L >= nwg) return false;
+  const int wgid = (L & 7) * (nwg >> 3) + (L >> 3);
+  const int nig = 8 * nN, gid = wgid / nig, fm = gid * 8, gsz = (nM - fm) < 8 ? (nM - fm) : 8;
+  u.pm = fm + ((wgid % nig) % gsz);
+  u.pn = (wgid % nig) / gsz;
+  return true;
+}
+
 template <int EPI>
-DI void gemm_phase(const Params& p, int layer, const u16* __restrict__ A, int lda, const u16* __restrict__ Bt, int K, int tilesN,
-                   int goff, char* lds) {
-  u16* As = (u16*)lds;
-  u16* Bs = As + 2 * 128 * 72;
-  const int t = tid_(), l = t & 63, w = t >> 6, wm = w >> 1, wn = w & 1, c = l & 31, hf = l >> 5;
-  const int lrow = t >> 3, lch = t & 7;
-  const int nk = K >> 6;
-  const int ntiles = (MTOK / 128) * tilesN;
-  const bool even = (layer & 1) == 0;
-  const int eo = layer >> 1;
-  float* X = p.out + OUT_X;
-  for (int tile = bid_(); tile < ntiles; tile += gridDim.x) {
-    const int tm = tile / tilesN, tn = tile - tm * tilesN;
-    const u16* Ag = A + (size_t)(tm * 128 + lrow) * lda + lch * 8;
-    const u16* Bg = Bt + (size_t)(tn * 128 + lrow) * K + lch * 8;
-    f32x16 acc[2][2];
-#pragma unroll
-    for (int i = 0; i < 2; ++i)
-#pragma unroll
-      for (int j = 0; j < 2; ++j)
-#pragma unroll
-        for (int r = 0; r < 16; ++r) acc[i][j][r] = 0.f;
-    u32x4 ra[4], rb[4];
-#pragma unroll
-    for (int i = 0; i < 4; ++i) {
-      ra[i] = *(const u32x4*)(Ag + (size_t)i * 32 * lda);
-      rb[i] = *(const u32x4*)(Bg + (size_t)i * 32 * K);
-    }
-#pragma unroll
-    for (int i = 0; i < 4; ++i) {
-      *(u32x4*)(As + (lrow + 32 * i) * 72 + lch * 8) = ra[i];
-      *(u32x4*)(Bs + (lrow + 32 * i) * 72 + lch * 8) = rb[i];
-    }
-    __syncthreads();
-    for (int kt = 0; kt < nk; ++kt) {
-      const int cur = kt & 1;
-      if (kt + 1 < nk) {
-#pragma unroll
-        for (int i = 0; i < 4; ++i) {
-          ra[i] = *(const u32x4*)(Ag + (size_t)i * 32 * lda + (kt + 1) * 64);
-          rb[i] = *(const u32x4*)(Bg + (size_t)i * 32 * K + (kt + 1) * 64);
+DI void gemm_epi(const Params& p, int layer, int goff, const f32x4 (&acc)[2][2][4][2], const Unit& u, int wr, int wc, int fr, int fq) {
+  const int row0 = u.pm * G_BM + wr * 64 + fr;
+  if (EPI == EPI_RESID) {
+    float* X = p.out + OUT_X;
+    const int col0 = u.pn * G_BM + wc * 32 + 4 * fq;
+    const float* gate = (const float*)(p.ws + WS_MOD) + (size_t)(layer * 5 + mod_index(u.pm * G_BM)) * 6144 + goff + col0;
+    f32x4 gv[2][2];
+#pragma unroll
+    for (int bj = 0; bj < 2; ++bj)
+#pragma unroll
+      for (int n = 0; n < 2; ++n) gv[bj][n] = *(const f32x4*)(gate + bj * G_HALF + n * 16);
+#pragma unroll
+    for (int ai = 0; ai < 2; ++ai)
+#pragma unroll
+      for (int m = 0; m < 4; ++m) {
+        float* rowp = X + (size_t)(row0 + ai * G_HALF + m * 16) * D + col0;
+#pragma unroll
+        for (int bj = 0; bj < 2; ++bj)
+#pragma unroll
+          for (int n = 0; n < 2; ++n) {
+            f32x4* px = (f32x4*)(rowp + bj * G_HALF + n * 16);
+            const f32x4 x = *px;
+            *px = ALPHA * x + gv[bj][n] * acc[ai][bj][m][n];
+          }
+      }
+  } else if (EPI == EPI_RELU2) {
+    u16* FFH = (u16*)(p.ws + WS_FFH);
+    const int col0 = u.pn * G_BM + wc * 32 + 8 * fq;
+#pragma unroll
+    for (int ai = 0; ai < 2; ++ai)
+#pragma unroll
+      for (int m = 0; m < 4; ++m) {
+        u16* rowp = FFH + (size_t)(row0 + ai * G_HALF + m * 16) * FF + col0;
+#pragma unroll
+        for (int bj = 0; bj < 2; ++bj) {
+          f32x4 v0 = acc[ai][bj][m][0], v1 = acc[ai][bj][m][1];
+#pragma unroll
+          for (int j = 0; j < 4; ++j) { v0[j] = fmaxf(v0[j], 0.f); v0[j] *= v0[j]; v1[j] = fmaxf(v1[j], 0.f); v1[j] *= v1[j]; }
+          u32x4 w;
+          w[0] = pk2(v0[0], v0[1]); w[1] = pk2(v0[2], v0[3]); w[2] = pk2(v1[0], v1[1]); w[3] = pk2(v1[2], v1[3]);
+          *(u32x4*)(rowp + bj * G_HALF) = w;
         }
       }
-      const u16* ab = As + cur * 128 * 72 + (wm * 64 + c) * 72 + hf * 8;
-      const u16* bb = Bs + cur * 128 * 72 + (wn * 64 + c) * 72 + hf * 8;
-#pragma unroll
-      for (int ks = 0; ks < 4; ++ks) {
-        b16x8 a0 = *(const b16x8*)(ab + ks * 16);
-        b16x8 a1 = *(const b16x8*)(ab + 32 * 72 + ks * 16);
-        b16x8 b0 = *(const b16x8*)(bb + ks * 16);
-        b16x8 b1 = *(const b16x8*)(bb + 32 * 72 + ks * 16);
-        acc[0][0] = MFMA(a0, b0, acc[0][0]);
-        acc[0][1] = MFMA(a0, b1, acc[0][1]);
-        acc[1][0] = MFMA(a1, b0, acc[1][0]);
-        acc[1][1] = MFMA(a1, b1, acc[1][1]);
-      }
-      if (kt + 1 < nk) {
-        const int nx = cur ^ 1;
-#pragma unroll
-        for (int i = 0; i < 4; ++i) {
-          *(u32x4*)(As + nx * 128 * 72 + (lrow + 32 * i) * 72 + lch * 8) = ra[i];
-          *(u32x4*)(Bs + nx * 128 * 72 + (lrow + 32 * i) * 72 + lch * 8) = rb[i];
+  } else {
+    const bool even = (layer & 1) == 0;
+    const int eo = layer >> 1;
+    u16* PROJ = (u16*)(p.ws + WS_PROJ);
+    u16* PROJT = (u16*)(p.ws + WS_PROJT);
+    const f32x4* ROPE4 = (const f32x4*)(p.ws + WS_ROPE);
+    const bool latent = u.pm * G_BM >= MC;
+#pragma unroll
+    for (int bj = 0; bj < 2; ++bj) {
+      const int colg = u.pn * G_BM + bj * G_HALF + wc * 32;
+      const int col0 = colg + 8 * fq;
+      const bool rope = latent && (even ? (colg >= 1536 && colg < 2560) : (colg < 640));
+      const int trb = tr_row(even, colg);
+      const int seg = (colg >> 5) & 1;
+      float* cdst = nullptr;
+      int cld = 64;
+      if (!latent) {
+        const int b = (u.pm * G_BM) >> 8;
+        if (even) {
+          if (colg >= 2048 && colg < 2560) { const int jj = col0 - 2048; cdst = p.out + OUT_DIFF_K + ((size_t)((b * 2 + eo) * 8 + (jj >> 6)) * 256) * 64 + (jj & 63); }
+          else if (colg >= 2560) { const int jj = col0 - 2560; cdst = p.out + OUT_DIFF_V + ((size_t)((b * 2 + eo) * 4 + (jj >> 7)) * 256) * 128 + (jj & 127); cld = 128; }
+        } else {
+          if (colg >= 512 && colg < 640) { const int jj = col0 - 512; cdst = p.out + OUT_SWA_K + ((size_t)((b * 2 + eo) * 2 + (jj >> 6)) * 256) * 64 + (jj & 63); }
+          else if (colg >= 640 && colg < 768) { const int jj = col0 - 640; cdst = p.out + OUT_SWA_V + ((size_t)((b * 2 + eo) * 2 + (jj >> 6)) * 256) * 64 + (jj & 63); }
         }
       }
-      __syncthreads();
-    }
-    const int rowt = tm * 128;
-    if (EPI == EPI_RESID) {
-      const float* gate = (const float*)(p.ws + WS_MOD) + (size_t)(layer * 5 + mod_index(rowt)) * 6144 + goff;
-#pragma unroll
-      for (int mt = 0; mt < 2; ++mt)
-#pragma unroll
-        for (int nt = 0; nt < 2; ++nt) {
-          const int col = tn * 128 + wn * 64 + nt * 32 + c;
-          const float g = gate[col];
-#pragma unroll
-          for (int r = 0; r < 16; ++r) {
-            const int row = rowt + wm * 64 + mt * 32 + 8 * (r >> 2) + 4 * hf + (r & 3);
-            float* px = X + (size_t)row * D + col;
-            *px = ALPHA * (*px) + g * acc[mt][nt][r];
+#pragma unroll
+      for (int ai = 0; ai < 2; ++ai)
+#pragma unroll
+        for (int m = 0; m < 4; ++m) {
+          const int row = row0 + ai * G_HALF + m * 16;
+          float v[8];
+#pragma unroll
+          for (int j = 0; j < 4; ++j) { v[j] = acc[ai][bj][m][0][j]; v[4 + j] = acc[ai][bj][m][1][j]; }
+          if (rope) {
+            const int tpos = (row - MC) & 2047;
+            const f32x4* cs = ROPE4 + (size_t)(tpos * 32 + seg * 16 + 8 * (fq & 1)) / 2;
+#pragma unroll
+            for (int q = 0; q < 4; ++q) {
+              const f32x4 t4 = cs[q];
+              const float pa = __shfl_xor(v[2 * q], 32), pb = __shfl_xor(v[2 * q + 1], 32);
+              v[2 * q] = (fq & 2) ? (v[2 * q] * t4[0] + pa * t4[1]) : (v[2 * q] * t4[0] - pa * t4[1]);
+              v[2 * q + 1] = (fq & 2) ? (v[2 * q + 1] * t4[2] + pb * t4[3]) : (v[2 * q + 1] * t4[2] - pb * t4[3]);
+            }
+          }
+          u32x4 w;
+          w[0] = pk2(v[0], v[1]); w[1] = pk2(v[2], v[3]); w[2] = pk2(v[4], v[5]); w[3] = pk2(v[6], v[7]);
+          *(u32x4*)(PROJ + (size_t)row * LDP + col0) = w;
+          if (trb >= 0) {
+            u16* tp = PROJT + (size_t)(trb + 8 * fq) * MTOK + row;
+#pragma unroll
+            for (int j = 0; j < 4; ++j) {
+              tp[(size_t)(2 * j) * MTOK] = (u16)(w[j] & 0xffffu);
+              tp[(size_t)(2 * j + 1) * MTOK] = (u16)(w[j] >> 16);
+            }
+          }
+          if (cdst) {
+            float* d = cdst + (size_t)(row & 255) * cld;
+            *(f32x4*)d = (f32x4){v[0], v[1], v[2], v[3]};
+            *(f32x4*)(d + 4) = (f32x4){v[4], v[5], v[6], v[7]};
           }
         }
-    } else if (EPI == EPI_RELU2) {
-      u16* FFH = (u16*)(p.ws + WS_FFH);
-#pragma unroll
-      for (int mt = 0; mt < 2; ++mt)
-#pragma unroll
-        for (int nt = 0; nt < 2; ++nt) {
-          const int col = tn * 128 + wn * 64 + nt * 32 + c;
-#pragma unroll
-          for (int r = 0; r < 16; ++r) {
-            const int row = rowt + wm * 64 + mt * 32 + 8 * (r >> 2) + 4 * hf + (r & 3);
-            float v = fmaxf(acc[mt][nt][r], 0.f);
-            FFH[(size_t)row * FF + col] = (u16)(pk2(v * v, 0.f) & 0xffffu);
-          }
-        }
-    } else {
-      u16* PROJ = (u16*)(p.ws + WS_PROJ);
-      u16* PROJT = (u16*)(p.ws + WS_PROJT);
-      const f32x2* ROPE = (const f32x2*)(p.ws + WS_ROPE);
-      const bool latent = rowt >= MC;
-#pragma unroll
-      for (int mt = 0; mt < 2; ++mt)
-#pragma unroll
-        for (int nt = 0; nt < 2; ++nt) {
-          const int colb = tn * 128 + wn * 64 + nt * 32;
-          const int col = colb + c;
-          const int rowb = rowt + wm * 64 + mt * 32;
-          float v[16];
-#pragma unroll
-          for (int r = 0; r < 16; ++r) v[r] = acc[mt][nt][r];
-          const bool rope = latent && (even ? (colb >= 1536 && colb < 2560) : (colb < 640));
-          if (rope) {
-#pragma unroll
-            for (int r = 0; r < 16; ++r) {
-              const int row = rowb + 8 * (r >> 2) + 4 * hf + (r & 3);
-              const int tpos = (row - MC) & 2047;
-              const float partner = __shfl_xor(v[r], 16);
-              const f32x2 cs = ROPE[tpos * 32 + nt * 16 + (c & 15)];
-              v[r] = (c & 16) ? (v[r] * cs[0] + partner * cs[1]) : (v[r] * cs[0] - partner * cs[1]);
-            }
-          }
-#pragma unroll
-          for (int r = 0; r < 16; ++r) {
-            const int row = rowb + 8 * (r >> 2) + 4 * hf + (r & 3);
-            PROJ[(size_t)row * LDP + col] = (u16)(pk2(v[r], 0.f) & 0xffffu);
-          }
-          const int trb = tr_row(even, colb);
-          if (trb >= 0) {
-#pragma unroll
-            for (int g = 0; g < 4; ++g) {
-              u32x2 pv;
-              pv[0] = pk2(v[4 * g], v[4 * g + 1]);
-              pv[1] = pk2(v[4 * g + 2], v[4 * g + 3]);
-              *(u32x2*)(PROJT + (size_t)(trb + c) * MTOK + rowb + 8 * g + 4 * hf) = pv;
-            }
-          }
-          if (!latent) {
-            float* dst = nullptr;
-            int ldt = 64;
-            const int b = rowb >> 8;
-            if (even) {
-              if (colb >= 2048 && colb < 2560) {
-                const int j = col - 2048;
-                dst = p.out + OUT_DIFF_K + ((size_t)((b * 2 + eo) * 8 + (j >> 6)) * 256) * 64 + (j & 63);
-              } else if (colb >= 2560) {
-                const int j = col - 2560;
-                dst = p.out + OUT_DIFF_V + ((size_t)((b * 2 + eo) * 4 + (j >> 7)) * 256) * 128 + (j & 127);
-                ldt = 128;
-              }
-            } else {
-              if (colb >= 512 && colb < 640) {
-                const int j = col - 512;
-                dst = p.out + OUT_SWA_K + ((size_t)((b * 2 + eo) * 2 + (j >> 6)) * 256) * 64 + (j & 63);
-              } else if (colb >= 640 && colb < 768) {
-                const int j = col - 640;
-                dst = p.out + OUT_SWA_V + ((size_t)((b * 2 + eo) * 2 + (j >> 6)) * 256) * 64 + (j & 63);
-              }
-            }
-            if (dst) {
-#pragma unroll
-              for (int r = 0; r < 16; ++r) {
-                const int tt = (rowb & 255) + 8 * (r >> 2) + 4 * hf + (r & 3);
-                dst[(size_t)tt * ldt] = v[r];
-              }
-            }
-          }
-        }
-    }
-  }
+    }
+  }
+}
+
+template <int EPI>
+DI void gemm_phase(const Params& p, int layer, const u16* __restrict__ A, const u16* __restrict__ Bt, int K, int nN, int goff, char* lds_) {
+  constexpr bool PERM = (EPI != EPI_RESID);
+  LAS unsigned char* lds = (LAS unsigned char*)lds_;
+  const int tid = rtid_(), wid = __builtin_amdgcn_readfirstlane(tid >> 6), lane = tid & 63, wr = wid >> 2, wc = wid & 3, fr = lane & 15, fq = lane >> 4;
+  const int nt = K / G_BK;
+  const int nM = MTOK / G_BM, G = gridDim.x, cidx = rbid_();
+  unsigned voffA[2], voffB[2];
+#pragma unroll
+  for (int i = 0; i < 2; ++i) {
+    int R, C;
+    stage_rc(tid * 16 + i * 8192, R, C);
+    const int Rb = PERM ? ((R & ~31) + perm32(R & 31)) : R;
+    voffA[i] = (unsigned)(R * K + C) * 2u;
+    voffB[i] = (unsigned)(Rb * K + C) * 2u;
+  }
+  const size_t kstep = (size_t)(G_BK * 2);
+  const size_t hstep = (size_t)G_HALF * K * 2;
+  const size_t tstep = 2 * hstep;
+  const unsigned ldsw = (unsigned)wid * 1024u;
+  const int aoff = lds_byte(wr * 64 + fr, fq * 8), boff = lds_byte(wc * 32 + fr, fq * 8);
+#define PG8_SA(b, h) (((b) * 2 + (h)) * G_HTB)
+#define PG8_SB(b, h) ((4 + (b) * 2 + (h)) * G_HTB)
+#define PG8_STAGE(bufoff, gbase, voff) do { _Pragma("unroll") for (int _i = 0; _i < 2; ++_i) \
+    __builtin_amdgcn_global_load_lds((const unsigned*)((const char*)(gbase) + (voff)[_i]), (LAS unsigned*)(lds + (bufoff) + ldsw + _i * 8192), 16, 0, 0); } while (0)
+#define PG8_LDA(dst, b, h) do { _Pragma("unroll") for (int m = 0; m < 4; ++m) _Pragma("unroll") for (int k = 0; k < 2; ++k) dst[m][k] = *(const LAS s16x8*)(lds + PG8_SA(b, h) + aoff + m * 2048 + k * 1024); } while (0)
+#define PG8_LDB(dst, b, h) do { _Pragma("unroll") for (int n = 0; n < 2; ++n) _Pragma("unroll") for (int k = 0; k < 2; ++k) dst[n][k] = *(const LAS s16x8*)(lds + PG8_SB(b, h) + boff + n * 2048 + k * 1024); } while (0)
+#define PG8_MMA(ai, bj, At_, Bt_) do { __builtin_amdgcn_s_setprio(1); _Pragma("unroll") for (int m = 0; m < 4; ++m) _Pragma("unroll") for (int n = 0; n < 2; ++n) _Pragma("unroll") for (int k = 0; k < 2; ++k) \
+    acc[ai][bj][m][n] = __builtin_amdgcn_mfma_f32_16x16x32_bf16(__builtin_bit_cast(b16x8, Bt_[n][k]), __builtin_bit_cast(b16x8, At_[m][k]), acc[ai][bj][m][n], 0, 0, 0); __builtin_amdgcn_s_setprio(0); } while (0)
+#define PG8_WAIT_V(n) asm volatile("s_waitcnt vmcnt(" #n ")" ::: "memory")
+#define PG8_WAIT_L(n) asm volatile("s_waitcnt lgkmcnt(" #n ")" ::: "memory")
+#define PG8_BAR __builtin_amdgcn_s_barrier()
+#define PG8_SCHED __builtin_amdgcn_sched_barrier(0)
+  Unit cur, nxt;
+  int ui = 0;
+  if (!unit_next(0, cidx, G, nM, nN, cur)) return;
+  f32x4 acc[2][2][4][2];
+#pragma unroll
+  for (int a = 0; a < 2; ++a)
+#pragma unroll
+    for (int b = 0; b < 2; ++b)
+#pragma unroll
+      for (int m = 0; m < 4; ++m)
+#pragma unroll
+        for (int n = 0; n < 2; ++n) acc[a][b][m][n] = (f32x4){0.f, 0.f, 0.f, 0.f};
+  s16x8 At[4][2], B0[2][2], B1[2][2];
+  const char* cA = (const char*)A + (size_t)cur.pm * tstep;
+  const char* cB = (const char*)Bt + (size_t)cur.pn * tstep;
+  PG8_STAGE(PG8_SB(0, 0), cB, voffB); PG8_STAGE(PG8_SA(0, 0), cA, voffA); PG8_STAGE(PG8_SB(0, 1), cB + hstep, voffB); PG8_STAGE(PG8_SA(0, 1), cA + hstep, voffA);
+  if (wr == 1) PG8_BAR;
+  PG8_WAIT_V(4); PG8_BAR;
+  PG8_STAGE(PG8_SB(1, 0), cB + kstep, voffB); PG8_STAGE(PG8_SA(1, 0), cA + kstep, voffA); PG8_STAGE(PG8_SB(1, 1), cB + hstep + kstep, voffB);
+  PG8_WAIT_V(6); PG8_BAR;
+  for (;;) {
+    const bool has_next = unit_next(ui + 1, cidx, G, nM, nN, nxt);
+    const char* nA = has_next ? (const char*)A + (size_t)nxt.pm * tstep : cA;
+    const char* nB = has_next ? (const char*)Bt + (size_t)nxt.pn * tstep : cB;
+    for (int t = 0; t < nt; t += 2) {
+      const bool last = (t == nt - 2);
+      const char* a1 = cA + (size_t)(t + 1) * kstep;
+      const char* a2 = last ? nA : cA + (size_t)(t + 2) * kstep;
+      const char* b2 = last ? nB : cB + (size_t)(t + 2) * kstep;
+      const char* a3 = a2 + kstep;
+      const char* b3 = b2 + kstep;
+      PG8_LDB(B0, 0, 0); PG8_SCHED; PG8_LDA(At, 0, 0); PG8_STAGE(PG8_SA(1, 1), a1 + hstep, voffA);
+      PG8_WAIT_L(8); PG8_BAR; PG8_WAIT_L(0); PG8_MMA(0, 0, At, B0); PG8_BAR; PG8_SCHED;
+      PG8_LDB(B1, 0, 1); PG8_STAGE(PG8_SB(0, 0), b2, voffB);
+      PG8_BAR; PG8_WAIT_L(0); PG8_MMA(0, 1, At, B1); PG8_BAR;
+      PG8_LDA(At, 0, 1); PG8_STAGE(PG8_SA(0, 0), a2, voffA);
+      PG8_BAR; PG8_WAIT_L(0); PG8_MMA(1, 0, At, B0); PG8_BAR; PG8_SCHED;
+      PG8_STAGE(PG8_SB(0, 1), b2 + hstep, voffB);
+      PG8_WAIT_V(6); PG8_BAR; PG8_MMA(1, 1, At, B1); PG8_BAR;
+      PG8_LDB(B0, 1, 0); PG8_SCHED; PG8_LDA(At, 1, 0); PG8_STAGE(PG8_SA(0, 1), a2 + hstep, voffA);
+      PG8_WAIT_L(8); PG8_BAR; PG8_WAIT_L(0); PG8_MMA(0, 0, At, B0); PG8_BAR; PG8_SCHED;
+      PG8_LDB(B1, 1, 1); PG8_STAGE(PG8_SB(1, 0), b3, voffB);
+      PG8_BAR; PG8_WAIT_L(0); PG8_MMA(0, 1, At, B1); PG8_BAR;
+      PG8_LDA(At, 1, 1); PG8_STAGE(PG8_SA(1, 0), a3, voffA);
+      PG8_BAR; PG8_WAIT_L(0); PG8_MMA(1, 0, At, B0); PG8_BAR; PG8_SCHED;
+      PG8_STAGE(PG8_SB(1, 1), b3 + hstep, voffB);
+      PG8_WAIT_V(6); PG8_BAR; PG8_MMA(1, 1, At, B1); PG8_BAR;
+    }
+    gemm_epi<EPI>(p, layer, goff, acc, cur, wr, wc, fr, fq);
+    if (!has_next) break;
+#pragma unroll
+    for (int a = 0; a < 2; ++a)
+#pragma unroll
+      for (int b = 0; b < 2; ++b)
+#pragma unroll
+        for (int m = 0; m < 4; ++m)
+#pragma unroll
+          for (int n = 0; n < 2; ++n) acc[a][b][m][n] = (f32x4){0.f, 0.f, 0.f, 0.f};
+    cur = nxt; cA = nA; cB = nB; ++ui;
+  }
+  PG8_WAIT_V(0);
+  if (wr == 0) PG8_BAR;
+  PG8_BAR;
+#undef PG8_SA
+#undef PG8_SB
+#undef PG8_STAGE
+#undef PG8_LDA
+#undef PG8_LDB
+#undef PG8_MMA
+#undef PG8_WAIT_V
+#undef PG8_WAIT_L
+#undef PG8_BAR
+#undef PG8_SCHED
 }
 
 struct KSeg {
@@ -744,7 +811,7 @@
   }
   const int nitems = 512 + 256 + 1536;
   if (even) {
-    for (int item = bid_(); item < nitems; item += gridDim.x) {
+    for (int item = bid_(); item < nitems; item += gsz_()) {
       if (item >= 768) { lin_g1_item(p, layer, item - 768, lds); continue; }
       KSeg sA, sB;
       sB.k0 = sB.k1 = sB.vt = nullptr; sB.ldk = sB.ldv = 0; sB.ntiles = 0; sB.kpos0 = 0; sB.masked = 0;
@@ -769,7 +836,7 @@
                            MIX + (row0 + qb * 64) * D + 512 + h * 128, lds);
     }
   } else {
-    for (int item = bid_(); item < nitems; item += gridDim.x) {
+    for (int item = bid_(); item < nitems; item += gsz_()) {
       if (item >= 768) { lin_g1_item(p, layer, item - 768, lds); continue; }
       KSeg sA, sB;
       sB.k0 = sB.k1 = sB.vt = nullptr; sB.ldk = sB.ldv = 0; sB.ntiles = 0; sB.kpos0 = 0; sB.masked = 0;
@@ -779,7 +846,7 @@
       const int b = lat ? (i2 >> 7) : (i2 >> 4), h = lat ? ((i2 >> 4) & 7) : ((i2 >> 1) & 7), qb = lat ? (i2 & 15) : (i2 & 1);
       const int kv = h >> 2;
       const size_t row0 = lat ? MC + (size_t)b * 2048 : (size_t)b * 256;
-      const int ks = lat ? max(0, qb * 128 - 128) : 0, ke = lat ? min(2048, qb * 128 + 256) : 256;
+      const int ks = lat ? min(max(0, qb * 128 - 128), 2048 - 384) : 0, ke = lat ? ks + 384 : 256;
       KSeg own;
       own.k0 = own.k1 = PROJ + (row0 + ks) * LDP + 512 + kv * 64; own.ldk = LDP;
       own.vt = PROJT + (size_t)(kv * 64) * MTOK + row0 + ks; own.ldv = MTOK; own.ntiles = (ke - ks) >> 6; own.kpos0 = ks; own.masked = lat ? 1 : 0;
@@ -802,7 +869,7 @@
   float* X = p.out + OUT_X;
   u16* H = (u16*)(p.ws + WS_H);
   const float* MOD = (const float*)(p.ws + WS_MOD);
-  for (int row = bid_() * 4 + w; row < MTOK; row += gridDim.x * 4) {
+  for (int row = bid_() * 4 + w; row < MTOK; row += gsz_() * 4) {
     f32x4 v[4];
     if (mode == 1) {
       const float* src = row < MC ? p.x_prompt + (size_t)row * D : p.x_sample + (size_t)(row - MC) * D;
@@ -916,7 +983,7 @@
 DI void prep_phase(const Params& p, char* lds) {
   const int t = tid_();
   constexpr int N_MOD = 384, N_TR = 24480, N_CK = 640, N_ROPE = 32;
-  for (int item = bid_(); item < N_MOD + N_TR + N_CK + N_ROPE; item += gridDim.x) {
+  for (int item = bid_(); item < N_MOD + N_TR + N_CK + N_ROPE; item += gsz_()) {
     if (item < N_MOD) {
       prep_mod_item(p, item, lds);
     } else if (item < N_MOD + N_TR) {
@@ -924,7 +991,7 @@
       const float* src; u16* dst; int K, N, per; size_t sstride, dstride;
       if (i < 3072) { src = p.w_in_even; dst = (u16*)(p.ws + WS_WT_IN_E); K = 1024; N = 3072; per = 1536; sstride = (size_t)1024 * 3072; dstride = sstride; }
       else if (i < 4096) { i -= 3072; src = p.w_out_even; dst = (u16*)(p.ws + WS_WT_OUT_E); K = 1024; N = 1024; per = 512; sstride = (size_t)1024 * 1024; dstride = sstride; }
-      else if (i < 6432) { i -= 4096; src = p.w_in_odd; dst = (u16*)(p.ws + WS_WT_IN_O); K = 1024; N = 2336; per = 1168; sstride = (size_t)1024 * 2336; dstride = (size_t)2432 * 1024; }
+      else if (i < 6432) { i -= 4096; src = p.w_in_odd; dst = (u16*)(p.ws + WS_WT_IN_O); K = 1024; N = 2336; per = 1168; sstride = (size_t)1024 * 2336; dstride = (size_t)2560 * 1024; }
       else if (i < 7456) { i -= 6432; src = p.w_out_odd; dst = (u16*)(p.ws + WS_WT_OUT_O); K = 1024; N = 1024; per = 512; sstride = (size_t)1024 * 1024; dstride = sstride; }
       else if (i < 15648) { i -= 7456; src = p.w_ff1; dst = (u16*)(p.ws + WS_WT_FF1); K = 1024; N = 4096; per = 2048; sstride = (size_t)1024 * 4096; dstride = sstride; }
       else if (i < 23840) { i -= 15648; src = p.w_ff2; dst = (u16*)(p.ws + WS_WT_FF2); K = 4096; N = 1024; per = 2048; sstride = (size_t)1024 * 4096; dstride = sstride; }
@@ -970,7 +1037,6 @@
 #define XB_TOPGEN   3392
 #define XCD_BAR_WORDS 3456
 #define XB_SPIN_CAP (1u << 22)
-#define LAS __attribute__((address_space(3)))
 DI unsigned xb_ld(unsigned* p) { return __hip_atomic_load(p, __ATOMIC_RELAXED, __HIP_MEMORY_SCOPE_AGENT); }
 DI unsigned xb_add(unsigned* p, unsigned v) { return __hip_atomic_fetch_add(p, v, __ATOMIC_RELAXED, __HIP_MEMORY_SCOPE_AGENT); }
 DI unsigned xb_xcc_id() { return (unsigned)__builtin_amdgcn_s_getreg((3 << 11) | 20) & 0xFu; }
@@ -1027,10 +1093,12 @@
 #ifndef PH_MASK
 #define PH_MASK 0xfff
 #endif
-DI void run_phase(const Params& p0, int ph, char* lds) {
+DI void run_phase(const Params& p0, int ph, char* lds0) {
   Params p = p0;
   asm volatile("" : "+s"(p.ws), "+s"(p.out));
-  if (ph == 0) { if (PH_MASK & 0x200) prep_phase(p, lds); return; }
+  char* lds = lds0;
+  char* vl = lds0 + vb_() * 49152;
+  if (ph == 0) { if (PH_MASK & 0x200) prep_phase(p, vl); return; }
   if (ph == 1) { if (PH_MASK & 0x400) ln_phase(p, 1, nullptr, nullptr, 0, 0, 1024); return; }
   const int layer = (ph - 2) / 9, sub = (ph - 2) % 9;
   const bool even = (layer & 1) == 0;
@@ -1039,32 +1107,32 @@
   if (!((PH_MASK >> sub) & 1)) return;
   switch (sub) {
     case 0:
-      if (even) gemm_phase<EPI_PROJ>(p, layer, H, D, (const u16*)(p.ws + WS_WT_IN_E) + (size_t)eo * 3072 * 1024, 1024, 24, 0, lds);
-      else gemm_phase<EPI_PROJ>(p, layer, H, D, (const u16*)(p.ws + WS_WT_IN_O) + (size_t)eo * 2432 * 1024, 1024, 19, 0, lds);
+      if (even) gemm_phase<EPI_PROJ>(p, layer, H, (const u16*)(p.ws + WS_WT_IN_E) + (size_t)eo * 3072 * 1024, 1024, 12, 0, lds);
+      else gemm_phase<EPI_PROJ>(p, layer, H, (const u16*)(p.ws + WS_WT_IN_O) + (size_t)eo * 2560 * 1024, 1024, 10, 0, lds);
       break;
-    case 1: mix_phase(p, layer, lds); break;
+    case 1: mix_phase(p, layer, vl); break;
     case 2:
-      for (int item = bid_(); item < 5120; item += gridDim.x) lin_scan_item(p, layer, item);
+      for (int item = bid_(); item < 5120; item += gsz_()) lin_scan_item(p, layer, item);
       break;
     case 3:
-      for (int item = bid_(); item < 768; item += gridDim.x) lin_g3_item(p, layer, item, lds);
+      for (int item = bid_(); item < 768; item += gsz_()) lin_g3_item(p, layer, item, vl);
       break;
     case 4:
-      gemm_phase<EPI_RESID>(p, layer, H, D, (const u16*)(p.ws + (even ? WS_WT_OUT_E : WS_WT_OUT_O)) + (size_t)eo * 1024 * 1024, 1024, 8, 2048, lds);
+      gemm_phase<EPI_RESID>(p, layer, H, (const u16*)(p.ws + (even ? WS_WT_OUT_E : WS_WT_OUT_O)) + (size_t)eo * 1024 * 1024, 1024, 4, 2048, lds);
       break;
     case 5: ln_phase(p, 0, p.ln_g + (layer * 2) * 1024, p.ln_b + (layer * 2) * 1024, layer, 3072, 4096); break;
     case 6:
-      gemm_phase<EPI_RELU2>(p, layer, H, D, (const u16*)(p.ws + WS_WT_FF1) + (size_t)layer * 4096 * 1024, 1024, 32, 0, lds);
+      gemm_phase<EPI_RELU2>(p, layer, H, (const u16*)(p.ws + WS_WT_FF1) + (size_t)layer * 4096 * 1024, 1024, 16, 0, lds);
       break;
     case 7:
-      gemm_phase<EPI_RESID>(p, layer, (const u16*)(p.ws + WS_FFH), FF, (const u16*)(p.ws + WS_WT_FF2) + (size_t)layer * 4096 * 1024, 4096, 8, 5120, lds);
+      gemm_phase<EPI_RESID>(p, layer, (const u16*)(p.ws + WS_FFH), (const u16*)(p.ws + WS_WT_FF2) + (size_t)layer * 4096 * 1024, 4096, 4, 5120, lds);
       break;
     case 8: ln_phase(p, 0, p.ln_g + (layer * 2 + 1) * 1024, p.ln_b + (layer * 2 + 1) * 1024, layer < 3 ? layer + 1 : -1, 0, 1024); break;
   }
 }
 
-__global__ void __launch_bounds__(256, 2) mega_kernel(Params p) {
-  __shared__ __attribute__((aligned(16))) char lds[73728];
+__global__ void __launch_bounds__(512) mega_kernel(Params p) {
+  __shared__ __attribute__((aligned(16))) char lds[131072];
   __shared__ uint4 xb_words;
   cg::grid_group grid = cg::this_grid();
   if (threadIdx.x == 0) xb_words = make_uint4(0u, 0u, 0u, 0u);
@@ -1086,9 +1154,9 @@
     int dev = 0, cus = 0, per_cu = 0;
     hipGetDevice(&dev);
     hipDeviceGetAttribute(&cus, hipDeviceAttributeMultiprocessorCount, dev);
-    hipOccupancyMaxActiveBlocksPerMultiprocessor(&per_cu, mega_kernel, 256, 0);
+    hipOccupancyMaxActiveBlocksPerMultiprocessor(&per_cu, mega_kernel, 512, 0);
     if (per_cu < 1) per_cu = 1;
-    if (per_cu > 2) per_cu = 2;
+    if (per_cu > 1) per_cu = 1;
     grid_blocks = cus * per_cu;
     if (ws_size < WS_END) fprintf(stderr, "kernel_launch: workspace too small: %zu < %zu\n", ws_size, (size_t)WS_END);
   }
@@ -1102,13 +1170,13 @@
   p.ph_lo = 0;
   p.ph_hi = NPH;
   void* args[] = {&p};
-  hipError_t e = hipLaunchCooperativeKernel((void*)mega_kernel, dim3(grid_blocks), dim3(256), args, 0, stream);
+  hipError_t e = hipLaunchCooperativeKernel((void*)mega_kernel, dim3(grid_blocks), dim3(512), args, 0, stream);
   if (e != hipSuccess) fprintf(stderr, "cooperative launch failed: %s (grid %d)\n", hipGetErrorString(e), grid_blocks);
 #else
   for (int ph = 0; ph < NPH; ++ph) {
     p.ph_lo = ph;
     p.ph_hi = ph + 1;
-    hipLaunchKernelGGL(mega_kernel, dim3(grid_blocks), dim3(256), 0, stream, p);
+    hipLaunchKernelGGL(mega_kernel, dim3(grid_blocks), dim3(512), 0, stream, p);
   }
 #endif
 }
```

After: 3.195 ms. -17.4%, faster.
